# Optimization experiments

Measured on AMD Instinct MI355X. Metric: run time of the kernel, lower is better.

Reference implementation:

```python
"""Hybrid diffusion / flow-matching backbone: one inference step of DEPTH=4 trunk layers.

Each layer is one sandwich-normalised, adaLN-modulated mixer sub-layer:
  h = RMSNorm_pre(x) * (1 + scale) + shift        (shift, scale, gate = Linear(SiLU(cond)))
  x = x + gate * RMSNorm_post(Mixer(h))
Even layers: one combined input projection -> [2-D neighbourhood attention heads | multi-head latent
attention heads | SiLU gate paths]; gated head-group outputs are concatenated into one output projection.
Odd layers: differential attention over the full width with a SiLU gate path, one output projection.
Context tokens (cond = c_ctx) read only context tokens; latent tokens (cond = c) read their latent keys
(window for neighbourhood heads, all latents for MLA / differential heads) plus all cached context keys
in one softmax. Latent tokens form a grid of width GRID_W; context has no position.

Inputs:
  x_prompt       (BATCH, SEQ, D_MODEL)            context tokens of new requests
  x_sample       (DEC_BATCH, DEC_SEQ, D_MODEL)    noisy latent tokens
  cache_na_k     (DEC_BATCH, N_EVEN, PAST_LEN, NA_HEADS, NA_DIM)
  cache_na_v     (DEC_BATCH, N_EVEN, PAST_LEN, NA_HEADS, NA_DIM)
  cache_mla_ckv  (DEC_BATCH, N_EVEN, PAST_LEN, MLA_KV_LORA)   normalised compressed KV latent
  cache_mla_kpe  (DEC_BATCH, N_EVEN, PAST_LEN, MLA_ROPE)      decoupled key (context: unrotated)
  cache_diff_k   (DEC_BATCH, N_ODD, PAST_LEN, DIFF_HEADS, 2*DIFF_D)
  cache_diff_v   (DEC_BATCH, N_ODD, PAST_LEN, DIFF_HEADS, 2*DIFF_D)
  c (DEC_BATCH, D_MODEL), c_ctx (D_MODEL,), then weights.
Output tuple:
  (y_prompt (BATCH, SEQ, D_MODEL), y_sample (DEC_BATCH, DEC_SEQ, D_MODEL),
   new_na_k, new_na_v, new_mla_ckv, new_mla_kpe, new_diff_k, new_diff_v)
  where the new_* arrays have the cache layouts above with leading dim BATCH and length SEQ.
"""
import math
import jax, jax.numpy as jnp
from jax import lax
import numpy as np

D_MODEL = 2048
BATCH = 32
SEQ = 256
DEPTH = 4
DEC_BATCH = 8
DEC_SEQ = 2048
PAST_LEN = 512

GRID_W = 64
WIN_R = 8
WIN_C = 16
Q_BLOCK = 128
EPS = 1e-6
ROPE_BASE = 10000.0
N_EVEN = (DEPTH + 1) // 2
N_ODD = DEPTH // 2
NA_DIM = 128
NA_WIDTH = D_MODEL // 2
NA_HEADS = NA_WIDTH // NA_DIM
MLA_NOPE = 128
MLA_ROPE = 64
MLA_V = 128
MLA_WIDTH = D_MODEL // 2
MLA_HEADS = MLA_WIDTH // MLA_V
MLA_Q_LORA = D_MODEL // 4
MLA_KV_LORA = D_MODEL // 8
EVEN_SPLITS = (NA_WIDTH, NA_WIDTH, NA_WIDTH, NA_WIDTH, MLA_Q_LORA, MLA_KV_LORA, MLA_ROPE, MLA_WIDTH)
EVEN_IN = 4 * NA_WIDTH + MLA_Q_LORA + MLA_KV_LORA + MLA_ROPE + MLA_WIDTH
DIFF_HEADS = 8
DIFF_D = D_MODEL // (2 * DIFF_HEADS)
DIFF_WIDTH = 2 * DIFF_HEADS * DIFF_D
ODD_IN = 4 * DIFF_WIDTH
NA_SCALE = NA_DIM ** -0.5
MLA_SCALE = (MLA_NOPE + MLA_ROPE) ** -0.5
DIFF_SCALE = DIFF_D ** -0.5


def _split(x, sizes):
    out, start = [], 0
    for s in sizes:
        out.append(x[..., start:start + s])
        start += s
    return out


def rmsnorm(x, g):
    x32 = x.astype(jnp.float32)
    y = x32 * lax.rsqrt(jnp.mean(x32 * x32, axis=-1, keepdims=True) + EPS)
    return (y * g.astype(jnp.float32)).astype(x.dtype)


def modulation(cond, w_ada, b_ada):
    ada = (jax.nn.silu(cond) @ w_ada + b_ada)[:, None, :]
    return jnp.split(ada, 3, axis=-1)


def rope_1d(x, pos):
    half = x.shape[-1] // 2
    inv = ROPE_BASE ** (-jnp.arange(half, dtype=jnp.float32) / half)
    ang = pos.astype(jnp.float32)[:, None] * inv[None, :]
    cos = jnp.cos(ang)[:, None, :]
    sin = jnp.sin(ang)[:, None, :]
    x1 = x[..., :half].astype(jnp.float32)
    x2 = x[..., half:].astype(jnp.float32)
    return jnp.concatenate([x1 * cos - x2 * sin, x2 * cos + x1 * sin], axis=-1).astype(x.dtype)


def axial_rope(x, rows, cols):
    a = x.shape[-1] // 2
    return jnp.concatenate([rope_1d(x[..., :a], rows), rope_1d(x[..., a:], cols)], axis=-1)


def dense_attention(q, k, v, scale):
    B, Sq, H, d = q.shape
    nb = Sq // Q_BLOCK
    qb = q.reshape(B, nb, Q_BLOCK, H, d).transpose(1, 0, 2, 3, 4)

    def block(q_blk):
        s = jnp.einsum('bqhd,bkhd->bhqk', q_blk, k).astype(jnp.float32) * scale
        p = jax.nn.softmax(s, axis=-1).astype(v.dtype)
        return jnp.einsum('bhqk,bkhd->bqhd', p, v)

    o = lax.map(block, qb)
    return o.transpose(1, 0, 2, 3, 4).reshape(B, Sq, H, v.shape[-1])


def na_tables(rows):
    wr = min(WIN_R, rows)
    r = np.arange(rows)
    c = np.arange(GRID_W)
    rs = np.clip(r - wr // 2, 0, rows - wr)
    cs = np.clip(c - WIN_C // 2, 0, GRID_W - WIN_C)
    kr = rs[:, None] + np.arange(wr)[None, :]
    kc = cs[:, None] + np.arange(WIN_C)[None, :]
    key_idx = kr[:, None, :, None] * GRID_W + kc[None, :, None, :]
    dr = kr - r[:, None]
    dc = kc - c[:, None]
    bias_idx = (dr[:, None, :, None] + WIN_R - 1) * (2 * WIN_C - 1) + (dc[None, :, None, :] + WIN_C - 1)
    K = wr * WIN_C
    return (jnp.asarray(key_idx.reshape(rows, GRID_W, K), dtype=jnp.int32),
            jnp.asarray(bias_idx.reshape(rows, GRID_W, K), dtype=jnp.int32))


def na_latent(q, k, v, k_ctx, v_ctx, rpb):
    B, S, H, d = q.shape
    rows = S // GRID_W
    key_idx, bias_idx = na_tables(rows)
    rpb_flat = rpb.reshape(H, -1)
    qr = q.reshape(B, rows, GRID_W, H, d).transpose(1, 0, 2, 3, 4)

    def row_block(args):
        q_blk, kidx, bidx = args
        k_win = k[:, kidx]
        v_win = v[:, kidx]
        bias = rpb_flat[:, bidx].astype(jnp.float32)
        s_win = jnp.einsum('bqhd,bqkhd->bhqk', q_blk, k_win).astype(jnp.float32) * NA_SCALE + bias[None]
        s_ctx = jnp.einsum('bqhd,bkhd->bhqk', q_blk, k_ctx).astype(jnp.float32) * NA_SCALE
        p = jax.nn.softmax(jnp.concatenate([s_win, s_ctx], axis=-1), axis=-1).astype(v.dtype)
        K = kidx.shape[-1]
        return (jnp.einsum('bhqk,bqkhd->bqhd', p[..., :K], v_win)
                + jnp.einsum('bhqk,bkhd->bqhd', p[..., K:], v_ctx))

    o = lax.map(row_block, (qr, key_idx, bias_idx))
    return o.transpose(1, 0, 2, 3, 4).reshape(B, S, H, d)


def even_project(h, w_in, g_q, w_uq, g_kv):
    B, S, _ = h.shape
    qa, ka, va, ga, cq, ckv_raw, kpe, gb = _split(h @ w_in, EVEN_SPLITS)
    heads = lambda t: t.reshape(B, S, NA_HEADS, NA_DIM)
    q_mla = (rmsnorm(cq, g_q) @ w_uq).reshape(B, S, MLA_HEADS, MLA_NOPE + MLA_ROPE)
    ckv = rmsnorm(ckv_raw, g_kv)
    return heads(qa), heads(ka), heads(va), ga, q_mla, ckv, kpe, gb


def mla_kv(ckv, kpe, w_ukv):
    B, S, _ = ckv.shape
    kv = (ckv @ w_ukv).reshape(B, S, MLA_HEADS, MLA_NOPE + MLA_V)
    k = jnp.concatenate([kv[..., :MLA_NOPE],
                         jnp.broadcast_to(kpe[:, :, None, :], (B, S, MLA_HEADS, MLA_ROPE))], axis=-1)
    return k, kv[..., MLA_NOPE:]


def even_merge(oa, ga, ob, gb, w_out):
    B, S = ga.shape[:2]
    y = jnp.concatenate([oa.reshape(B, S, -1) * jax.nn.silu(ga),
                         ob.reshape(B, S, -1) * jax.nn.silu(gb)], axis=-1)
    return y @ w_out


def even_context(h, w_in, w_out, g_q, w_uq, g_kv, w_ukv):
    qa, ka, va, ga, q_mla, ckv, kpe, gb = even_project(h, w_in, g_q, w_uq, g_kv)
    oa = dense_attention(qa, ka, va, NA_SCALE)
    kb, vb = mla_kv(ckv, kpe, w_ukv)
    ob = dense_attention(q_mla, kb, vb, MLA_SCALE)
    return even_merge(oa, ga, ob, gb, w_out), (ka, va, ckv, kpe)


def even_latent(h, ctx_k, ctx_v, ctx_ckv, ctx_kpe, rows, cols, w_in, w_out, rpb, g_q, w_uq, g_kv, w_ukv):
    qa, ka, va, ga, q_mla, ckv, kpe, gb = even_project(h, w_in, g_q, w_uq, g_kv)
    oa = na_latent(qa, ka, va, ctx_k, ctx_v, rpb)
    q_mla = jnp.concatenate([q_mla[..., :MLA_NOPE], axial_rope(q_mla[..., MLA_NOPE:], rows, cols)], axis=-1)
    kpe = axial_rope(kpe[:, :, None, :], rows, cols)[:, :, 0, :]
    kb_lat, vb_lat = mla_kv(ckv, kpe, w_ukv)
    kb_ctx, vb_ctx = mla_kv(ctx_ckv, ctx_kpe, w_ukv)
    ob = dense_attention(q_mla, jnp.concatenate([kb_ctx, kb_lat], axis=1),
                         jnp.concatenate([vb_ctx, vb_lat], axis=1), MLA_SCALE)
    return even_merge(oa, ga, ob, gb, w_out)


def odd_project(h, w_in):
    B, S, _ = h.shape
    q, k, v, g = jnp.split(h @ w_in, 4, axis=-1)
    q = q.reshape(B, S, DIFF_HEADS, 2, DIFF_D)
    k = k.reshape(B, S, DIFF_HEADS, 2, DIFF_D)
    v = v.reshape(B, S, DIFF_HEADS, 2 * DIFF_D)
    return q, k, v, g


def diff_rope(t, rows, cols):
    B, S = t.shape[:2]
    return axial_rope(t.reshape(B, S, 2 * DIFF_HEADS, DIFF_D), rows, cols).reshape(B, S, DIFF_HEADS, 2, DIFF_D)


def diff_attend(q, k, v, g, lam_params, g_sub, lam_init, w_out):
    B, S = q.shape[:2]
    o1 = dense_attention(q[..., 0, :], k[..., 0, :], v, DIFF_SCALE)
    o2 = dense_attention(q[..., 1, :], k[..., 1, :], v, DIFF_SCALE)
    lp = lam_params.astype(jnp.float32)
    lam = jnp.exp(jnp.sum(lp[0] * lp[1])) - jnp.exp(jnp.sum(lp[2] * lp[3])) + lam_init
    o = rmsnorm(o1 - lam.astype(o1.dtype) * o2, g_sub) * (1.0 - lam_init)
    return (o.reshape(B, S, -1) * jax.nn.silu(g)) @ w_out


def odd_context(h, w_in, w_out, lam_params, g_sub, lam_init):
    B, S, _ = h.shape
    q, k, v, g = odd_project(h, w_in)
    y = diff_attend(q, k, v, g, lam_params, g_sub, lam_init, w_out)
    return y, (k.reshape(B, S, DIFF_HEADS, 2 * DIFF_D), v)


def odd_latent(h, ctx_k, ctx_v, rows, cols, w_in, w_out, lam_params, g_sub, lam_init):
    B, L = ctx_k.shape[:2]
    q, k, v, g = odd_project(h, w_in)
    q = diff_rope(q, rows, cols)
    k = diff_rope(k, rows, cols)
    k_all = jnp.concatenate([ctx_k.reshape(B, L, DIFF_HEADS, 2, DIFF_D), k], axis=1)
    v_all = jnp.concatenate([ctx_v, v], axis=1)
    return diff_attend(q, k_all, v_all, g, lam_params, g_sub, lam_init, w_out)


def setup_inputs(seed: int = 0) -> dict:
    key = jax.random.key(seed)
    ks = jax.random.split(key, 32)
    nrm = lambda k, shape, s: jax.random.normal(k, shape, jnp.float32) * s
    D = D_MODEL
    return {
        'x_prompt': nrm(ks[0], (BATCH, SEQ, D), 1.0),
        'x_sample': nrm(ks[1], (DEC_BATCH, DEC_SEQ, D), 1.0),
        'cache_na_k': nrm(ks[2], (DEC_BATCH, N_EVEN, PAST_LEN, NA_HEADS, NA_DIM), 1.0),
        'cache_na_v': nrm(ks[3], (DEC_BATCH, N_EVEN, PAST_LEN, NA_HEADS, NA_DIM), 1.0),
        'cache_mla_ckv': nrm(ks[4], (DEC_BATCH, N_EVEN, PAST_LEN, MLA_KV_LORA), 1.0),
        'cache_mla_kpe': nrm(ks[5], (DEC_BATCH, N_EVEN, PAST_LEN, MLA_ROPE), 1.0),
        'cache_diff_k': nrm(ks[6], (DEC_BATCH, N_ODD, PAST_LEN, DIFF_HEADS, 2 * DIFF_D), 1.0),
        'cache_diff_v': nrm(ks[7], (DEC_BATCH, N_ODD, PAST_LEN, DIFF_HEADS, 2 * DIFF_D), 1.0),
        'c': nrm(ks[8], (DEC_BATCH, D), 1.0),
        'c_ctx': nrm(ks[9], (D,), 1.0),
        'w_ada': nrm(ks[10], (DEPTH, D, 3 * D), 0.5 * D ** -0.5),
        'b_ada': nrm(ks[11], (DEPTH, 3 * D), 0.01),
        'g_pre': 1.0 + nrm(ks[12], (DEPTH, D), 0.01),
        'g_post': 1.0 + nrm(ks[13], (DEPTH, D), 0.01),
        'w_in_even': nrm(ks[14], (N_EVEN, D, EVEN_IN), D ** -0.5),
        'w_out_even': nrm(ks[15], (N_EVEN, NA_WIDTH + MLA_WIDTH, D), (NA_WIDTH + MLA_WIDTH) ** -0.5),
        'na_rpb': nrm(ks[16], (N_EVEN, NA_HEADS, 2 * WIN_R - 1, 2 * WIN_C - 1), 0.1),
        'mla_g_q': 1.0 + nrm(ks[17], (N_EVEN, MLA_Q_LORA), 0.01),
        'mla_w_uq': nrm(ks[18], (N_EVEN, MLA_Q_LORA, MLA_HEADS * (MLA_NOPE + MLA_ROPE)), MLA_Q_LORA ** -0.5),
        'mla_g_kv': 1.0 + nrm(ks[19], (N_EVEN, MLA_KV_LORA), 0.01),
        'mla_w_ukv': nrm(ks[20], (N_EVEN, MLA_KV_LORA, MLA_HEADS * (MLA_NOPE + MLA_V)), MLA_KV_LORA ** -0.5),
        'w_in_odd': nrm(ks[21], (N_ODD, D, ODD_IN), D ** -0.5),
        'w_out_odd': nrm(ks[22], (N_ODD, DIFF_WIDTH, D), DIFF_WIDTH ** -0.5),
        'diff_lambda': nrm(ks[23], (N_ODD, 4, DIFF_D), 0.1),
        'diff_g': 1.0 + nrm(ks[24], (N_ODD, 2 * DIFF_D), 0.01),
    }


def reference(x_prompt, x_sample, cache_na_k, cache_na_v, cache_mla_ckv, cache_mla_kpe, cache_diff_k,
              cache_diff_v, c, c_ctx, w_ada, b_ada, g_pre, g_post, w_in_even, w_out_even, na_rpb,
              mla_g_q, mla_w_uq, mla_g_kv, mla_w_ukv, w_in_odd, w_out_odd, diff_lambda, diff_g):
    S = x_sample.shape[1]
    t = jnp.arange(S)
    rows = t // GRID_W
    cols = t % GRID_W
    xp, xs = x_prompt, x_sample
    na_k, na_v, mla_ckv, mla_kpe, diff_k, diff_v = [], [], [], [], [], []
    for l in range(DEPTH):
        i = l // 2
        sh_p, sc_p, gt_p = modulation(c_ctx[None, :], w_ada[l], b_ada[l])
        sh_s, sc_s, gt_s = modulation(c, w_ada[l], b_ada[l])
        hp = rmsnorm(xp, g_pre[l]) * (1.0 + sc_p) + sh_p
        hs = rmsnorm(xs, g_pre[l]) * (1.0 + sc_s) + sh_s
        if l % 2 == 0:
            yp, (ka, va, ckv, kpe) = even_context(hp, w_in_even[i], w_out_even[i], mla_g_q[i], mla_w_uq[i],
                                                  mla_g_kv[i], mla_w_ukv[i])
            na_k.append(ka)
            na_v.append(va)
            mla_ckv.append(ckv)
            mla_kpe.append(kpe)
            ys = even_latent(hs, cache_na_k[:, i], cache_na_v[:, i], cache_mla_ckv[:, i], cache_mla_kpe[:, i],
                             rows, cols, w_in_even[i], w_out_even[i], na_rpb[i], mla_g_q[i], mla_w_uq[i],
                             mla_g_kv[i], mla_w_ukv[i])
        else:
            lam_init = 0.8 - 0.6 * math.exp(-0.3 * l)
            yp, (kd, vd) = odd_context(hp, w_in_odd[i], w_out_odd[i], diff_lambda[i], diff_g[i], lam_init)
            diff_k.append(kd)
            diff_v.append(vd)
            ys = odd_latent(hs, cache_diff_k[:, i], cache_diff_v[:, i], rows, cols, w_in_odd[i], w_out_odd[i],
                            diff_lambda[i], diff_g[i], lam_init)
        xp = xp + gt_p * rmsnorm(yp, g_post[l])
        xs = xs + gt_s * rmsnorm(ys, g_post[l])
    return (xp, xs, jnp.stack(na_k, axis=1), jnp.stack(na_v, axis=1), jnp.stack(mla_ckv, axis=1),
            jnp.stack(mla_kpe, axis=1), jnp.stack(diff_k, axis=1), jnp.stack(diff_v, axis=1))
```

## Files before the change

kernel.hip:

```cpp
#include <hip/hip_runtime.h>
#include <hip/hip_cooperative_groups.h>
#include <cstdio>
#include <cstdint>
namespace cg = cooperative_groups;

#define DI __device__ __forceinline__
typedef unsigned short bfu;
using bf16x8 = __attribute__((ext_vector_type(8))) short;
using s16x4  = __attribute__((ext_vector_type(4))) short;
using f32x16 = __attribute__((ext_vector_type(16))) float;
using f32x4  = __attribute__((ext_vector_type(4))) float;
using u32x4  = __attribute__((ext_vector_type(4))) unsigned;
using u32x2  = __attribute__((ext_vector_type(2))) unsigned;
typedef __bf16 bf2_t __attribute__((ext_vector_type(2)));
typedef float f2_t __attribute__((ext_vector_type(2)));

constexpr int D = 2048, TP = 8192, TS = 16384, T = 24576, TALL = 28672;
constexpr int EVEN_IN = 5952, ODD_IN = 8192;
constexpr float EPS = 1e-6f;
constexpr float LOG2E = 1.4426950408889634f;
constexpr float LOG2_ROPE = 13.287712379549449f;

constexpr size_t OUT_YP = 0, OUT_YS = 16777216, OUT_NAK = 50331648, OUT_NAV = 67108864, OUT_CKV = 83886080,
                 OUT_KPE = 88080384, OUT_DK = 89128960, OUT_DV = 122683392;

constexpr size_t al256(size_t x) { return (x + 255) / 256 * 256; }
constexpr size_t WS_WT_IN_E = 0;
constexpr int EVEN_PAD = 6144;
constexpr size_t WS_WT_IN_O = WS_WT_IN_E + al256((size_t)2 * EVEN_PAD * D * 2);
constexpr size_t WS_WT_OUT_E = WS_WT_IN_O + al256((size_t)2 * ODD_IN * D * 2);
constexpr size_t WS_WT_OUT_O = WS_WT_OUT_E + al256((size_t)2 * D * D * 2);
constexpr size_t WS_WT_UQ = WS_WT_OUT_O + al256((size_t)2 * D * D * 2);
constexpr size_t WS_WT_UKV = WS_WT_UQ + al256((size_t)2 * 1536 * 512 * 2);
constexpr size_t WS_C_NAK = WS_WT_UKV + al256((size_t)2 * 2048 * 256 * 2);
constexpr size_t WS_C_NAV = WS_C_NAK + al256((size_t)8 * 2 * 512 * 1024 * 2);
constexpr size_t WS_C_DK = WS_C_NAV + al256((size_t)8 * 2 * 512 * 1024 * 2);
constexpr size_t WS_C_DV = WS_C_DK + al256((size_t)8 * 2 * 512 * 2048 * 2);
constexpr size_t WS_MODP = WS_C_DV + al256((size_t)8 * 2 * 512 * 2048 * 2);
constexpr size_t WS_HBUF = WS_MODP + al256((size_t)4 * 4 * 9 * 6144 * 4);
constexpr size_t WS_CQN = WS_HBUF;
constexpr size_t WS_CKVN = WS_HBUF + al256((size_t)T * 512 * 2);
constexpr size_t WS_PBUF = WS_HBUF + al256((size_t)T * D * 2);
constexpr size_t WS_YBUF = WS_PBUF;
constexpr size_t WS_QM = WS_PBUF + al256((size_t)T * EVEN_IN * 2);
constexpr size_t WS_KMLA = WS_QM + al256((size_t)T * 1536 * 2);
constexpr size_t WS_VMLA = WS_KMLA + al256((size_t)TALL * 1536 * 2);
constexpr size_t WS_END_EVEN = WS_VMLA + al256((size_t)TALL * 1024 * 2);
constexpr size_t WS_SCR = WS_PBUF + al256((size_t)T * ODD_IN * 2);
constexpr size_t WS_END_ODD = WS_SCR + (size_t)1024 * 131072;
constexpr size_t WS_NEED = WS_END_EVEN > WS_END_ODD ? WS_END_EVEN : WS_END_ODD;

struct Params {
  const float* in[25];
  float* out;
  char* ws;
  int lo, hi;
};

DI unsigned cvtpk(float lo, float hi) {
  f2_t v = {lo, hi};
  bf2_t b = __builtin_convertvector(v, bf2_t);
  return __builtin_bit_cast(unsigned, b);
}
DI bfu f2bf(float x) { return (bfu)(cvtpk(x, 0.f) & 0xffffu); }
DI float bf2f(bfu b) { return __uint_as_float(((unsigned)b) << 16); }
DI float bflo(unsigned u) { return __uint_as_float(u << 16); }
DI float bfhi(unsigned u) { return __uint_as_float(u & 0xffff0000u); }
DI int opaque(int x) { asm volatile("" : "+v"(x)); return x; }
DI int crow(int r, int hi) { return (r & 3) + 8 * (r >> 2) + 4 * hi; }
DI float silu(float x) { return x / (1.f + __expf(-x)); }
DI f32x16 mfma(bf16x8 a, bf16x8 b, f32x16 c) { return __builtin_amdgcn_mfma_f32_32x32x16_bf16(a, b, c, 0, 0, 0); }
DI float wave_sum(float v) {
#pragma unroll
  for (int o = 32; o >= 1; o >>= 1) v += __shfl_xor(v, o);
  return v;
}
DI float block_sum(float v, float* red, int tid) {
  v = wave_sum(v);
  __syncthreads();
  if ((tid & 63) == 0) red[tid >> 6] = v;
  __syncthreads();
  const int hb = (tid >> 8) * 4;
  return red[hb] + red[hb + 1] + red[hb + 2] + red[hb + 3];
}
DI float modval(const Params& p, int l, int r, int n) {
  const float* mp = (const float*)(p.ws + WS_MODP);
  float s = p.in[11][l * 6144 + n];
#pragma unroll
  for (int ks = 0; ks < 4; ++ks) s += mp[((size_t)(ks * 4 + l) * 9 + r) * 6144 + n];
  return s;
}

DI void prep_mod_item(const Params& p, int item, char* lds) {
  const int tid = opaque(threadIdx.x), lane = tid & 63, wid = tid >> 6;
  const int ks = item & 3, cgp = (item >> 2) % 24, l = item / 96;
  float* scond = (float*)lds;
  float* red = (float*)(lds + 18432);
  for (int idx = tid; idx < 9 * 512; idx += 512) {
    int r = idx >> 9, kk = idx & 511;
    float cv = r < 8 ? p.in[8][r * 2048 + ks * 512 + kk] : p.in[9][ks * 512 + kk];
    scond[idx] = silu(cv);
  }
  __syncthreads();
  const float* W = p.in[10] + ((size_t)l * 2048 + ks * 512 + wid * 64) * 6144 + cgp * 256 + lane * 4;
  float acc[9][4];
#pragma unroll
  for (int r = 0; r < 9; ++r) { acc[r][0] = 0; acc[r][1] = 0; acc[r][2] = 0; acc[r][3] = 0; }
  for (int kk = 0; kk < 64; kk += 4) {
    f32x4 w[4];
#pragma unroll
    for (int u = 0; u < 4; ++u) w[u] = *(const f32x4*)(W + (size_t)(kk + u) * 6144);
#pragma unroll
    for (int u = 0; u < 4; ++u) {
#pragma unroll
      for (int r = 0; r < 9; ++r) {
        float s = scond[r * 512 + wid * 64 + kk + u];
        acc[r][0] += s * w[u][0]; acc[r][1] += s * w[u][1]; acc[r][2] += s * w[u][2]; acc[r][3] += s * w[u][3];
      }
    }
  }
#pragma unroll
  for (int r = 0; r < 9; ++r) {
    f32x4 v = {acc[r][0], acc[r][1], acc[r][2], acc[r][3]};
    *(f32x4*)(red + (wid * 9 + r) * 256 + lane * 4) = v;
  }
  __syncthreads();
  float* mp = (float*)(p.ws + WS_MODP);
  for (int idx = tid; idx < 9 * 256; idx += 512) {
    int r = idx >> 8, cc = idx & 255;
    float s = 0.f;
#pragma unroll
    for (int w = 0; w < 8; ++w) s += red[(w * 9 + r) * 256 + cc];
    mp[((size_t)(ks * 4 + l) * 9 + r) * 6144 + cgp * 256 + cc] = s;
  }
  __syncthreads();
}

DI int swap45(int n) { return (n & ~0x30) | ((n & 0x10) << 1) | ((n & 0x20) >> 1); }

DI void prep_transpose_tile(const float* __restrict__ src, bfu* __restrict__ dst, int K, int N, int k0, int n0, char* lds, int tid) {
  float* tl = (float*)lds + (tid >> 8) * (64 * 65);
  const int t4 = tid & 255;
#pragma unroll
  for (int i = 0; i < 4; ++i) {
    int kr = (t4 >> 4) + 16 * i, nc = (t4 & 15) * 4;
    f32x4 v = *(const f32x4*)(src + (size_t)(k0 + kr) * N + n0 + nc);
    tl[kr * 65 + nc + 0] = v[0]; tl[kr * 65 + nc + 1] = v[1]; tl[kr * 65 + nc + 2] = v[2]; tl[kr * 65 + nc + 3] = v[3];
  }
  __syncthreads();
  {
    int n = t4 >> 2, kseg = (t4 & 3) * 16;
    unsigned w[8];
#pragma unroll
    for (int e = 0; e < 8; ++e) w[e] = cvtpk(tl[(kseg + 2 * e) * 65 + n], tl[(kseg + 2 * e + 1) * 65 + n]);
    u32x4 a = {w[0], w[1], w[2], w[3]}, b = {w[4], w[5], w[6], w[7]};
    bfu* d = dst + (size_t)swap45(n0 + n) * K + k0 + kseg;
    *(u32x4*)d = a; *(u32x4*)(d + 8) = b;
  }
  __syncthreads();
}

DI void phase_prep(const Params& p, char* lds) {
  constexpr int N_MOD = 384, N_TR_L = 9440, N_TRP = N_TR_L, N_CV = 1536;
  for (int item = blockIdx.x; item < N_MOD + N_TRP + N_CV; item += gridDim.x) {
    if (item < N_MOD) { prep_mod_item(p, item, lds); continue; }
    const int tid = opaque(threadIdx.x);
    int it = item - N_MOD;
    if (it < N_TRP) {
      int tl = it * 2 + (tid >> 8);
      int i = tl / N_TR_L, r = tl % N_TR_L;
      const float* src; bfu* dst; int K, N;
      if (r < 2976) { src = p.in[14] + (size_t)i * 2048 * EVEN_IN; dst = (bfu*)(p.ws + WS_WT_IN_E) + (size_t)i * EVEN_PAD * 2048; K = 2048; N = EVEN_IN; }
      else if ((r -= 2976) < 1024) { src = p.in[15] + (size_t)i * 2048 * 2048; dst = (bfu*)(p.ws + WS_WT_OUT_E) + (size_t)i * 2048 * 2048; K = 2048; N = 2048; }
      else if ((r -= 1024) < 192) { src = p.in[18] + (size_t)i * 512 * 1536; dst = (bfu*)(p.ws + WS_WT_UQ) + (size_t)i * 1536 * 512; K = 512; N = 1536; }
      else if ((r -= 192) < 128) { src = p.in[20] + (size_t)i * 256 * 2048; dst = (bfu*)(p.ws + WS_WT_UKV) + (size_t)i * 2048 * 256; K = 256; N = 2048; }
      else if ((r -= 128) < 4096) { src = p.in[21] + (size_t)i * 2048 * ODD_IN; dst = (bfu*)(p.ws + WS_WT_IN_O) + (size_t)i * ODD_IN * 2048; K = 2048; N = ODD_IN; }
      else { r -= 4096; src = p.in[22] + (size_t)i * 2048 * 2048; dst = (bfu*)(p.ws + WS_WT_OUT_O) + (size_t)i * 2048 * 2048; K = 2048; N = 2048; }
      int nN = N / 64;
      int kt = r / nN, nt = r % nN;
      prep_transpose_tile(src, dst, K, N, kt * 64, nt * 64, lds, tid);
      continue;
    }
    it -= N_TRP;
    {
      size_t ch = (size_t)it * 4096;
      const float* src; bfu* dst;
      if (ch < 1048576) { src = p.in[2]; dst = (bfu*)(p.ws + WS_C_NAK); }
      else if ((ch -= 1048576) < 1048576) { src = p.in[3]; dst = (bfu*)(p.ws + WS_C_NAV); }
      else if ((ch -= 1048576) < 2097152) { src = p.in[6]; dst = (bfu*)(p.ws + WS_C_DK); }
      else { ch -= 2097152; src = p.in[7]; dst = (bfu*)(p.ws + WS_C_DV); }
#pragma unroll
      for (int u = 0; u < 8; ++u) {
        size_t c = ch + u * 512 + tid;
        f32x4 a = *(const f32x4*)(src + c * 8), b = *(const f32x4*)(src + c * 8 + 4);
        u32x4 w = {cvtpk(a[0], a[1]), cvtpk(a[2], a[3]), cvtpk(b[0], b[1]), cvtpk(b[2], b[3])};
        *(u32x4*)(dst + c * 8) = w;
      }
    }
  }
}

DI void phase_rows(const Params& p, int kind, int l, char* lds) {
  float* red = (float*)lds;
  const int tid = opaque(threadIdx.x), col = (tid & 255) * 8;
  const int rows_per = ((T / 2 + gridDim.x - 1) / gridDim.x) * 2;
  const int t_begin = blockIdx.x * rows_per;
  const int t_end = min(T, t_begin + rows_per);
  const int ln = kind == 0 ? 0 : l + 1;
  const bool do_h = ln < 4;
  int cur_r = -1;
  float sc[8], sh[8], gp[8], gate[8], gpo[8];
  bfu* hbuf = (bfu*)(p.ws + WS_HBUF);
  const float* ybuf = (const float*)(p.ws + WS_YBUF);
  for (int tt = t_begin; tt < t_end; tt += 2) {
    const int t = tt + (tid >> 8);
    const int r = t < TP ? 8 : (t - TP) >> 11;
    if (r != cur_r) {
      cur_r = r;
#pragma unroll
      for (int e = 0; e < 8; ++e) {
        if (do_h) {
          sh[e] = modval(p, ln, r, col + e);
          sc[e] = 1.f + modval(p, ln, r, 2048 + col + e);
          gp[e] = p.in[12][ln * 2048 + col + e];
        }
        if (kind == 1) {
          gate[e] = modval(p, l, r, 4096 + col + e);
          gpo[e] = p.in[13][l * 2048 + col + e];
        }
      }
    }
    const float* xin = (kind == 0 || l == 0) ? (t < TP ? p.in[0] + (size_t)t * D : p.in[1] + (size_t)(t - TP) * D) : p.out + (size_t)t * D;
    float x[8];
    { f32x4 a = *(const f32x4*)(xin + col), b = *(const f32x4*)(xin + col + 4);
      x[0] = a[0]; x[1] = a[1]; x[2] = a[2]; x[3] = a[3]; x[4] = b[0]; x[5] = b[1]; x[6] = b[2]; x[7] = b[3]; }
    if (kind == 1) {
      float y[8];
      { f32x4 a = *(const f32x4*)(ybuf + (size_t)t * D + col), b = *(const f32x4*)(ybuf + (size_t)t * D + col + 4);
        y[0] = a[0]; y[1] = a[1]; y[2] = a[2]; y[3] = a[3]; y[4] = b[0]; y[5] = b[1]; y[6] = b[2]; y[7] = b[3]; }
      float ss = 0;
#pragma unroll
      for (int e = 0; e < 8; ++e) ss += y[e] * y[e];
      ss = block_sum(ss, red, tid);
      float rstd = rsqrtf(ss * (1.f / 2048.f) + EPS);
#pragma unroll
      for (int e = 0; e < 8; ++e) x[e] = x[e] + gate[e] * (y[e] * rstd * gpo[e]);
      f32x4 a = {x[0], x[1], x[2], x[3]}, b = {x[4], x[5], x[6], x[7]};
      *(f32x4*)(p.out + (size_t)t * D + col) = a; *(f32x4*)(p.out + (size_t)t * D + col + 4) = b;
    }
    if (do_h) {
      float ss = 0;
#pragma unroll
      for (int e = 0; e < 8; ++e) ss += x[e] * x[e];
      ss = block_sum(ss, red, tid);
      float rstd = rsqrtf(ss * (1.f / 2048.f) + EPS);
      float h[8];
#pragma unroll
      for (int e = 0; e < 8; ++e) h[e] = x[e] * rstd * gp[e] * sc[e] + sh[e];
      u32x4 w = {cvtpk(h[0], h[1]), cvtpk(h[2], h[3]), cvtpk(h[4], h[5]), cvtpk(h[6], h[7])};
      *(u32x4*)(hbuf + (size_t)t * D + col) = w;
    }
  }
}

constexpr int GBM = 256, GBK = 64, GHALF = 128, GHT = GHALF * GBK;
enum { EPI_E1 = 0, EPI_O1 = 1, EPI_QM = 2, EPI_KV = 3, EPI_Y = 4 };

DI int lds_byte(int r, int c) {
  int st = (r >> 4) * 2 + (c >> 5), rr = r & 15, cc = c & 31, ob = rr * 64 + cc * 2;
  return st * 1024 + (ob ^ (((ob >> 9) & 1) << 5));
}
DI void stage_rc(int b, int& R, int& C) {
  int st = b / 1024, sb = b % 1024, swz = sb ^ (((sb >> 9) & 1) << 5);
  R = (st >> 1) * 16 + swz / 64; C = (st & 1) * 32 + (swz % 64) / 2;
}

template <int EPI>
DI void gemm256(const Params& p, const bfu* __restrict__ A, const bfu* __restrict__ Bt, const int K, const int brow, const int bcol,
                const int li, char* lds) {
  const int tid = opaque(threadIdx.x);
  bfu* shm = (bfu*)lds;
#define SA(b, h) (shm + ((b) * 2 + (h)) * GHT)
#define SB(b, h) (shm + (4 + (b) * 2 + (h)) * GHT)
#define STAGE(P_, BASE, br, kt) do { long _g = (long)(br) * K + (long)(kt) * GBK;                          \
    for (int _i = 0; _i < 2; ++_i) { int _b = tid * 16 + _i * 8192; int _r, _c; stage_rc(_b, _r, _c);      \
      __builtin_amdgcn_global_load_lds((const unsigned*)(BASE + _g + (long)_r * K + _c),                    \
        (__attribute__((address_space(3))) unsigned*)((char*)(P_) + _b), 16, 0, 0); } } while (0)
#define LDA(dst, b, h) for (int m = 0; m < 4; ++m) for (int k = 0; k < 2; ++k)                              \
    dst[m][k] = *reinterpret_cast<const bf16x8*>((char*)SA(b, h) + lds_byte(wr * 64 + m * 16 + fr, k * 32 + fq * 8))
#define LDB(dst, b, h) for (int n = 0; n < 2; ++n) for (int k = 0; k < 2; ++k)                              \
    dst[n][k] = *reinterpret_cast<const bf16x8*>((char*)SB(b, h) + lds_byte(wc * 32 + n * 16 + fr, k * 32 + fq * 8))
#define MMA(ai, bj, At_, Bt_) do { __builtin_amdgcn_s_setprio(1);                                            \
    for (int m = 0; m < 4; ++m) for (int n = 0; n < 2; ++n) for (int k = 0; k < 2; ++k)                      \
      acc[ai][bj][m][n] = __builtin_amdgcn_mfma_f32_16x16x32_bf16(At_[m][k], Bt_[n][k], acc[ai][bj][m][n], 0, 0, 0); \
    __builtin_amdgcn_s_setprio(0); } while (0)
#define WAIT_V(n) asm volatile("s_waitcnt vmcnt(" #n ")" ::: "memory")
#define WAIT_L(n) asm volatile("s_waitcnt lgkmcnt(" #n ")" ::: "memory")
#define BAR __builtin_amdgcn_s_barrier()
#define SCHED __builtin_amdgcn_sched_barrier(0)
  const int wid = tid >> 6, lane = tid & 63, wr = wid >> 2, wc = wid & 3, fr = lane & 15, fq = lane >> 4;
  f32x4 acc[2][2][4][2];
#pragma unroll
  for (int a_ = 0; a_ < 2; ++a_)
#pragma unroll
    for (int b_ = 0; b_ < 2; ++b_)
#pragma unroll
      for (int m = 0; m < 4; ++m)
#pragma unroll
        for (int n = 0; n < 2; ++n) { acc[a_][b_][m][n][0] = 0.f; acc[a_][b_][m][n][1] = 0.f; acc[a_][b_][m][n][2] = 0.f; acc[a_][b_][m][n][3] = 0.f; }
  bf16x8 At[4][2], B0[2][2], B1[2][2];
  const int nt = K / GBK;
  WAIT_V(0); BAR;
  STAGE(SB(0, 0), Bt, bcol, 0); STAGE(SA(0, 0), A, brow, 0);
  STAGE(SB(0, 1), Bt, bcol + GHALF, 0); STAGE(SA(0, 1), A, brow + GHALF, 0);
  if (wr == 1) BAR;
  WAIT_V(4); BAR;
  STAGE(SB(1, 0), Bt, bcol, 1); STAGE(SA(1, 0), A, brow, 1); STAGE(SB(1, 1), Bt, bcol + GHALF, 1);
  WAIT_V(6); BAR;
  for (int t = 0; t < nt - 2; t += 2) {
    LDB(B0, 0, 0); SCHED; LDA(At, 0, 0); STAGE(SA(1, 1), A, brow + GHALF, t + 1);
    WAIT_L(8); BAR; WAIT_L(0); MMA(0, 0, At, B0); BAR; SCHED;
    LDB(B1, 0, 1); STAGE(SB(0, 0), Bt, bcol, t + 2);
    BAR; WAIT_L(0); MMA(0, 1, At, B1); BAR;
    LDA(At, 0, 1); STAGE(SA(0, 0), A, brow, t + 2);
    BAR; WAIT_L(0); MMA(1, 0, At, B0); BAR; SCHED;
    STAGE(SB(0, 1), Bt, bcol + GHALF, t + 2);
    WAIT_V(6); BAR; MMA(1, 1, At, B1); BAR;
    LDB(B0, 1, 0); SCHED; LDA(At, 1, 0); STAGE(SA(0, 1), A, brow + GHALF, t + 2);
    WAIT_L(8); BAR; WAIT_L(0); MMA(0, 0, At, B0); BAR; SCHED;
    LDB(B1, 1, 1); STAGE(SB(1, 0), Bt, bcol, t + 3);
    BAR; WAIT_L(0); MMA(0, 1, At, B1); BAR;
    LDA(At, 1, 1); STAGE(SA(1, 0), A, brow, t + 3);
    BAR; WAIT_L(0); MMA(1, 0, At, B0); BAR; SCHED;
    STAGE(SB(1, 1), Bt, bcol + GHALF, t + 3);
    WAIT_V(6); BAR; MMA(1, 1, At, B1); BAR;
  }
  { LDB(B0, 0, 0); LDA(At, 0, 0); STAGE(SA(1, 1), A, brow + GHALF, nt - 1);
    BAR; WAIT_L(0); MMA(0, 0, At, B0); BAR;
    LDB(B1, 0, 1); BAR; WAIT_L(0); MMA(0, 1, At, B1); BAR;
    LDA(At, 0, 1); WAIT_V(4); BAR; WAIT_L(0); MMA(1, 0, At, B0); MMA(1, 1, At, B1); BAR; }
  { LDB(B0, 1, 0); LDA(At, 1, 0); WAIT_V(2); BAR; WAIT_L(0); MMA(0, 0, At, B0); BAR;
    LDB(B1, 1, 1); WAIT_V(0); BAR; WAIT_L(0); MMA(0, 1, At, B1); BAR;
    LDA(At, 1, 1); BAR; WAIT_L(0); MMA(1, 0, At, B0); MMA(1, 1, At, B1); BAR; }
  if (wr == 0) BAR;
#undef SA
#undef SB
#undef STAGE
#undef LDA
#undef LDB
#undef MMA
#undef WAIT_V
#undef WAIT_L
#undef BAR
#undef SCHED

  const int jr = (wc & 1) * 16 + fr;
  if constexpr (EPI == EPI_O1) {
    if (brow >= TP && bcol < 4096) {
      const float inv = exp2f(-(float)jr * (LOG2_ROPE / 32.f));
      const bool colrope = (wc >> 1) & 1;
#pragma unroll
      for (int ai = 0; ai < 2; ++ai)
#pragma unroll
        for (int m = 0; m < 4; ++m)
#pragma unroll
          for (int j = 0; j < 4; ++j) {
            int row = brow + ai * 128 + wr * 64 + m * 16 + fq * 4 + j;
            int s = (row - TP) & 2047;
            float ang = (float)(colrope ? (s & 63) : (s >> 6)) * inv;
            float cs = __cosf(ang), sn = __sinf(ang);
#pragma unroll
            for (int bj = 0; bj < 2; ++bj) {
              float x1 = acc[ai][bj][m][0][j], x2 = acc[ai][bj][m][1][j];
              acc[ai][bj][m][0][j] = x1 * cs - x2 * sn;
              acc[ai][bj][m][1][j] = x2 * cs + x1 * sn;
            }
          }
    }
  }
#pragma unroll
  for (int ai = 0; ai < 2; ++ai)
#pragma unroll
    for (int bj = 0; bj < 2; ++bj)
#pragma unroll
      for (int n = 0; n < 2; ++n) {
        const int colg = bcol + bj * 128 + (wc >> 1) * 64 + n * 32 + (wc & 1) * 16;
        const int col = colg + fr;
#pragma unroll
        for (int m = 0; m < 4; ++m)
#pragma unroll
          for (int j = 0; j < 4; ++j) {
            const int row = brow + ai * 128 + wr * 64 + m * 16 + fq * 4 + j;
            const float v = acc[ai][bj][m][n][j];
            if constexpr (EPI == EPI_E1) {
              if (colg < EVEN_IN) {
                ((bfu*)(p.ws + WS_PBUF))[(size_t)row * EVEN_IN + col] = f2bf(v);
                if (brow < TP) {
                  size_t orow = (size_t)((row >> 8) * 2 + li) * 256 + (row & 255);
                  if (colg >= 1024 && colg < 2048) p.out[OUT_NAK + orow * 1024 + (col - 1024)] = v;
                  else if (colg >= 2048 && colg < 3072) p.out[OUT_NAV + orow * 1024 + (col - 2048)] = v;
                  else if (colg >= 4864 && colg < 4928) p.out[OUT_KPE + orow * 64 + (col - 4864)] = v;
                }
              }
            } else if constexpr (EPI == EPI_O1) {
              ((bfu*)(p.ws + WS_PBUF))[(size_t)row * ODD_IN + col] = f2bf(v);
              if (brow < TP) {
                size_t orow = (size_t)((row >> 8) * 2 + li) * 256 + (row & 255);
                if (colg >= 2048 && colg < 4096) p.out[OUT_DK + orow * 2048 + (col - 2048)] = v;
                else if (colg >= 4096 && colg < 6144) p.out[OUT_DV + orow * 2048 + (col - 4096)] = v;
              }
            } else if constexpr (EPI == EPI_QM) {
              ((bfu*)(p.ws + WS_QM))[(size_t)row * 1536 + col] = f2bf(v);
            } else if constexpr (EPI == EPI_KV) {
              int hd = col >> 8, jj = col & 255;
              if (jj < 128) ((bfu*)(p.ws + WS_KMLA))[(size_t)row * 1536 + hd * 192 + jj] = f2bf(v);
              else ((bfu*)(p.ws + WS_VMLA))[(size_t)row * 1024 + hd * 128 + (jj - 128)] = f2bf(v);
            } else {
              ((float*)(p.ws + WS_YBUF))[(size_t)row * D + col] = v;
            }
          }
      }
}

DI int tile_id(int it) {
  const int G = gridDim.x;
  const int pb = (G & 7) == 0 ? (blockIdx.x & 7) * (G >> 3) + (blockIdx.x >> 3) : blockIdx.x;
  return it * G + pb;
}
DI void tile_mn(int id, int nN, int& m, int& n) {
  int grp = id / (8 * nN), rem = id % (8 * nN);
  m = grp * 8 + (rem & 7); n = rem >> 3;
}

DI void phase_mid(const Params& p, int li) {
  const int tid = opaque(threadIdx.x), lane = tid & 63, wid = tid >> 6;
  const bfu* P = (const bfu*)(p.ws + WS_PBUF);
  bfu* cqn = (bfu*)(p.ws + WS_CQN);
  bfu* ckvn = (bfu*)(p.ws + WS_CKVN);
  bfu* kmla = (bfu*)(p.ws + WS_KMLA);
  const float* gq = p.in[17] + li * 512;
  const float* gkv = p.in[19] + li * 256;
  for (int t = blockIdx.x * 8 + wid; t < TALL; t += gridDim.x * 8) {
    float kp;
    if (t < T) {
      const bfu* Pr = P + (size_t)t * EVEN_IN;
      {
        u32x4 w = *(const u32x4*)(Pr + 4096 + lane * 8);
        float v[8] = {bflo(w[0]), bfhi(w[0]), bflo(w[1]), bfhi(w[1]), bflo(w[2]), bfhi(w[2]), bflo(w[3]), bfhi(w[3])};
        float ss = 0;
#pragma unroll
        for (int e = 0; e < 8; ++e) ss += v[e] * v[e];
        ss = wave_sum(ss);
        float rstd = rsqrtf(ss * (1.f / 512.f) + EPS);
#pragma unroll
        for (int e = 0; e < 8; ++e) v[e] = v[e] * rstd * gq[lane * 8 + e];
        u32x4 o = {cvtpk(v[0], v[1]), cvtpk(v[2], v[3]), cvtpk(v[4], v[5]), cvtpk(v[6], v[7])};
        *(u32x4*)(cqn + (size_t)t * 512 + lane * 8) = o;
      }
      {
        u32x2 w = *(const u32x2*)(Pr + 4608 + lane * 4);
        float v[4] = {bflo(w[0]), bfhi(w[0]), bflo(w[1]), bfhi(w[1])};
        float ss = v[0] * v[0] + v[1] * v[1] + v[2] * v[2] + v[3] * v[3];
        ss = wave_sum(ss);
        float rstd = rsqrtf(ss * (1.f / 256.f) + EPS);
#pragma unroll
        for (int e = 0; e < 4; ++e) v[e] = v[e] * rstd * gkv[lane * 4 + e];
        u32x2 o = {cvtpk(v[0], v[1]), cvtpk(v[2], v[3])};
        *(u32x2*)(ckvn + (size_t)t * 256 + lane * 4) = o;
        if (t < TP) {
          size_t orow = (size_t)((t >> 8) * 2 + li) * 256 + (t & 255);
          f32x4 f = {v[0], v[1], v[2], v[3]};
          *(f32x4*)(p.out + OUT_CKV + orow * 256 + lane * 4) = f;
        }
      }
      kp = bf2f(Pr[4864 + lane]);
      if (t >= TP) {
        int s = (t - TP) & 2047;
        float pos = (float)(lane < 32 ? (s >> 6) : (s & 63));
        int jj = lane & 15;
        float inv = exp2f(-(float)jj * (LOG2_ROPE / 16.f));
        float ang = pos * inv;
        float cs = __cosf(ang), sn = __sinf(ang);
        float pv = __shfl_xor(kp, 16);
        kp = (lane & 16) ? (kp * cs + pv * sn) : (kp * cs - pv * sn);
      }
    } else {
      int ci = t - T;
      int b = ci >> 9, j = ci & 511;
      size_t crow_ = (size_t)(b * 2 + li) * 512 + j;
      f32x4 f = *(const f32x4*)(p.in[4] + crow_ * 256 + lane * 4);
      u32x2 o = {cvtpk(f[0], f[1]), cvtpk(f[2], f[3])};
      *(u32x2*)(ckvn + (size_t)t * 256 + lane * 4) = o;
      kp = p.in[5][crow_ * 64 + lane];
    }
    bfu kb = f2bf(kp);
#pragma unroll
    for (int hd = 0; hd < 8; ++hd) kmla[(size_t)t * 1536 + hd * 192 + 128 + lane] = kb;
  }
}

struct Seg { const bfu* K; const bfu* V; int ldk, ldv, n; };
constexpr int ATT_KB = 24576, ATT_VB = 16384, ATT_BUF = ATT_KB + ATT_VB;
constexpr int ATT_BIAS_OFF = 2 * ATT_BUF;
constexpr int ATT_TR_ROW = 132;

template <int DQK>
DI void attn_issue(const int tid, const bfu* __restrict__ Kp, const bfu* __restrict__ Vp, int ldk, int ldv, char* buf) {
  constexpr int KROWB = DQK * 2;
#pragma unroll
  for (int i = 0; i < DQK / 64; ++i) {
    int bb = i * 8192 + tid * 16, row = bb / KROWB, cpos = (bb % KROWB) >> 4, c = cpos ^ (row & 7);
    __builtin_amdgcn_global_load_lds((const unsigned*)(Kp + (size_t)row * ldk + c * 8),
                                     (__attribute__((address_space(3))) unsigned*)(buf + bb), 16, 0, 0);
  }
#pragma unroll
  for (int i = 0; i < 2; ++i) {
    int bb = i * 8192 + tid * 16, row = bb >> 8, cpos = (bb & 255) >> 4, c = cpos ^ ((row & 3) << 2);
    __builtin_amdgcn_global_load_lds((const unsigned*)(Vp + (size_t)row * ldv + c * 8),
                                     (__attribute__((address_space(3))) unsigned*)(buf + ATT_KB + bb), 16, 0, 0);
  }
}

template <int DQK, bool NA, bool ROPEQ>
DI void attn_core(const int tid, f32x16* o, const bfu* __restrict__ Qrow, const Seg& s0, const Seg& s1, float C, char* lds,
                  int gr, int gc, int kr0, float prow, float pcol) {
  constexpr int KROWB = DQK * 2;
  constexpr int ND = DQK / 16;
  const int lane = tid & 63, r32 = lane & 31, hh = lane >> 5;
  const float* sbias = (const float*)(lds + ATT_BIAS_OFF);
  const int nt0 = s0.n >> 6, ntile = nt0 + (s1.n >> 6);
  __syncthreads();
  attn_issue<DQK>(tid, s0.K, s0.V, s0.ldk, s0.ldv, lds);
  bf16x8 qr[ND];
#pragma unroll
  for (int d0 = 0; d0 < ND; ++d0) qr[d0] = *(const bf16x8*)(Qrow + d0 * 16);
  if constexpr (ROPEQ) {
#pragma unroll
    for (int pr = 0; pr < 2; ++pr) {
      float pos = pr == 0 ? prow : pcol;
      bf16x8 a = qr[8 + 2 * pr], b = qr[9 + 2 * pr];
      float xa[8], xb[8];
#pragma unroll
      for (int e = 0; e < 8; ++e) {
        float inv = exp2f(-(float)(8 * hh + e) * (LOG2_ROPE / 16.f));
        float ang = pos * inv;
        float cs = __cosf(ang), sn = __sinf(ang);
        float x1 = bf2f((bfu)a[e]), x2 = bf2f((bfu)b[e]);
        xa[e] = x1 * cs - x2 * sn; xb[e] = x2 * cs + x1 * sn;
      }
      u32x4 wa = {cvtpk(xa[0], xa[1]), cvtpk(xa[2], xa[3]), cvtpk(xa[4], xa[5]), cvtpk(xa[6], xa[7])};
      u32x4 wb = {cvtpk(xb[0], xb[1]), cvtpk(xb[2], xb[3]), cvtpk(xb[4], xb[5]), cvtpk(xb[6], xb[7])};
      qr[8 + 2 * pr] = __builtin_bit_cast(bf16x8, wa); qr[9 + 2 * pr] = __builtin_bit_cast(bf16x8, wb);
    }
  }
#pragma unroll
  for (int d = 0; d < 4; ++d)
#pragma unroll
    for (int r = 0; r < 16; ++r) o[d][r] = 0.f;
  float m = -1e30f, l = 0.f;
  const int rs = min(max(gr - 4, 0), 24), cs_ = min(max(gc - 8, 0), 48);
  int kad[4];
#pragma unroll
  for (int q = 0; q < 4; ++q) kad[q] = r32 * KROWB + (((q * 2 + hh) ^ (r32 & 7)) << 4);
  const int q_ = (lane & 15) >> 2;
  int vad[4];
#pragma unroll
  for (int d = 0; d < 4; ++d) vad[d] = ATT_KB + (hh * 4 + q_) * 256 + ((d ^ q_) << 6) + (16 * ((lane >> 4) & 1) + 4 * (lane & 3)) * 2;
  for (int j = 0; j < ntile; ++j) {
    asm volatile("s_waitcnt vmcnt(0)" ::: "memory");
    __builtin_amdgcn_s_barrier();
    if (j + 1 < ntile) {
      const int jn = j + 1;
      const bool in0 = jn < nt0;
      const bfu* Kp = in0 ? s0.K + (size_t)(jn * 64) * s0.ldk : s1.K + (size_t)((jn - nt0) * 64) * s1.ldk;
      const bfu* Vp = in0 ? s0.V + (size_t)(jn * 64) * s0.ldv : s1.V + (size_t)((jn - nt0) * 64) * s1.ldv;
      attn_issue<DQK>(tid, Kp, Vp, in0 ? s0.ldk : s1.ldk, in0 ? s0.ldv : s1.ldv, lds + (jn & 1) * ATT_BUF);
    }
    const char* buf = lds + (j & 1) * ATT_BUF;
    f32x16 p0, p1;
#pragma unroll
    for (int r = 0; r < 16; ++r) { p0[r] = 0.f; p1[r] = 0.f; }
#pragma unroll
    for (int d0 = 0; d0 < ND; ++d0) {
      bf16x8 k0 = *(const bf16x8*)(buf + kad[d0 & 3] + (d0 >> 2) * 128);
      bf16x8 k1 = *(const bf16x8*)(buf + kad[d0 & 3] + (d0 >> 2) * 128 + 32 * KROWB);
      p0 = mfma(k0, qr[d0], p0);
      p1 = mfma(k1, qr[d0], p1);
    }
    if (NA && j >= nt0) {
      const int kr = kr0 + (j - nt0);
      const bool rowok = (kr >= rs) && (kr < rs + 8);
      const int brow = (kr - gr + 7) * 31 - gc + 15;
#pragma unroll
      for (int r = 0; r < 16; ++r) {
        int kc0 = crow(r, hh), kc1 = 32 + kc0;
        bool ok0 = rowok && (kc0 >= cs_) && (kc0 < cs_ + 16);
        bool ok1 = rowok && (kc1 >= cs_) && (kc1 < cs_ + 16);
        float b0 = sbias[ok0 ? brow + kc0 : 0], b1 = sbias[ok1 ? brow + kc1 : 0];
        p0[r] = ok0 ? p0[r] * C + b0 : -1e30f;
        p1[r] = ok1 ? p1[r] * C + b1 : -1e30f;
      }
    } else {
#pragma unroll
      for (int r = 0; r < 16; ++r) { p0[r] *= C; p1[r] *= C; }
    }
    float mx = p0[0];
#pragma unroll
    for (int r = 1; r < 16; ++r) mx = fmaxf(mx, p0[r]);
#pragma unroll
    for (int r = 0; r < 16; ++r) mx = fmaxf(mx, p1[r]);
    mx = fmaxf(mx, __shfl_xor(mx, 32));
    const float mn = fmaxf(m, mx);
    const float alpha = __builtin_amdgcn_exp2f(m - mn);
    m = mn;
    float ps = 0.f;
#pragma unroll
    for (int r = 0; r < 16; ++r) { p0[r] = __builtin_amdgcn_exp2f(p0[r] - mn); ps += p0[r]; }
#pragma unroll
    for (int r = 0; r < 16; ++r) { p1[r] = __builtin_amdgcn_exp2f(p1[r] - mn); ps += p1[r]; }
    ps += __shfl_xor(ps, 32);
    l = l * alpha + ps;
    if (__any(alpha != 1.f)) {
#pragma unroll
      for (int d = 0; d < 4; ++d)
#pragma unroll
        for (int r = 0; r < 16; ++r) o[d][r] *= alpha;
    }
    bf16x8 pa[4];
    {
      u32x4 w0 = {cvtpk(p0[0], p0[1]), cvtpk(p0[2], p0[3]), cvtpk(p0[4], p0[5]), cvtpk(p0[6], p0[7])};
      u32x4 w1 = {cvtpk(p0[8], p0[9]), cvtpk(p0[10], p0[11]), cvtpk(p0[12], p0[13]), cvtpk(p0[14], p0[15])};
      u32x4 w2 = {cvtpk(p1[0], p1[1]), cvtpk(p1[2], p1[3]), cvtpk(p1[4], p1[5]), cvtpk(p1[6], p1[7])};
      u32x4 w3 = {cvtpk(p1[8], p1[9]), cvtpk(p1[10], p1[11]), cvtpk(p1[12], p1[13]), cvtpk(p1[14], p1[15])};
      pa[0] = __builtin_bit_cast(bf16x8, w0); pa[1] = __builtin_bit_cast(bf16x8, w1);
      pa[2] = __builtin_bit_cast(bf16x8, w2); pa[3] = __builtin_bit_cast(bf16x8, w3);
    }
#pragma unroll
    for (int d = 0; d < 4; ++d) {
#pragma unroll
      for (int s = 0; s < 4; ++s) {
        s16x4 lo = __builtin_amdgcn_ds_read_tr16_b64_v4i16((s16x4 __attribute__((address_space(3)))*)(buf + vad[d] + (16 * s) * 256));
        s16x4 hi = __builtin_amdgcn_ds_read_tr16_b64_v4i16((s16x4 __attribute__((address_space(3)))*)(buf + vad[d] + (16 * s + 8) * 256));
        bf16x8 vb = {lo[0], lo[1], lo[2], lo[3], hi[0], hi[1], hi[2], hi[3]};
        o[d] = mfma(vb, pa[s], o[d]);
      }
    }
  }
  const float linv = 1.f / l;
#pragma unroll
  for (int d = 0; d < 4; ++d)
#pragma unroll
    for (int r = 0; r < 16; ++r) o[d][r] *= linv;
}

DI float* tr_stage(const int tid, const f32x16* o, char* lds) {
  const int lane = tid & 63, wid = tid >> 6, r32 = lane & 31, hh = lane >> 5;
  float* tr = (float*)lds + wid * (32 * ATT_TR_ROW);
  __syncthreads();
#pragma unroll
  for (int d = 0; d < 4; ++d)
#pragma unroll
    for (int g = 0; g < 4; ++g) {
      f32x4 v = {o[d][4 * g], o[d][4 * g + 1], o[d][4 * g + 2], o[d][4 * g + 3]};
      *(f32x4*)(tr + r32 * ATT_TR_ROW + d * 32 + 8 * g + 4 * hh) = v;
    }
  return tr;
}

DI void store_gated(const int tid, const Params& p, const f32x16* o, int t0, int gcol, int ocol, char* lds) {
  const int lane = tid & 63, wid = tid >> 6;
  const bfu* P = (const bfu*)(p.ws + WS_PBUF);
  bfu* O = (bfu*)(p.ws + WS_HBUF);
  const float* tr = tr_stage(tid, o, lds);
  for (int rr = 0; rr < 32; ++rr) {
    size_t t = (size_t)(t0 + wid * 32 + rr);
    f2_t v = *(const f2_t*)(tr + rr * ATT_TR_ROW + lane * 2);
    unsigned g = *(const unsigned*)(P + t * EVEN_IN + gcol + lane * 2);
    *(unsigned*)(O + t * D + ocol + lane * 2) = cvtpk(v[0] * silu(bflo(g)), v[1] * silu(bfhi(g)));
  }
}

DI void phase_attn_even(const Params& p, int li, char* lds) {
  const bfu* P = (const bfu*)(p.ws + WS_PBUF);
  const bfu* Qm = (const bfu*)(p.ws + WS_QM);
  const bfu* Km = (const bfu*)(p.ws + WS_KMLA);
  const bfu* Vm = (const bfu*)(p.ws + WS_VMLA);
  const bfu* cnk = (const bfu*)(p.ws + WS_C_NAK);
  const bfu* cnv = (const bfu*)(p.ws + WS_C_NAV);
  const float CM = 0.07216878364870322f * LOG2E;
  const float CN = 0.08838834764831845f * LOG2E;
  int item = blockIdx.x;
  for (; item < 512; item += gridDim.x) {
    const int tid = opaque(threadIdx.x), lane = tid & 63, wid = tid >> 6, r32 = lane & 31, hh = lane >> 5;
    f32x16 o[4];
    int b = item >> 6, hd = (item >> 3) & 7, qb = item & 7;
    int t0 = TP + b * 2048 + qb * 256;
    int trow = t0 + wid * 32 + r32;
    int s = qb * 256 + wid * 32 + r32;
    Seg s0 = {Km + (size_t)(T + b * 512) * 1536 + hd * 192, Vm + (size_t)(T + b * 512) * 1024 + hd * 128, 1536, 1024, 512};
    Seg s1 = {Km + (size_t)(TP + b * 2048) * 1536 + hd * 192, Vm + (size_t)(TP + b * 2048) * 1024 + hd * 128, 1536, 1024, 2048};
    attn_core<192, false, true>(tid, o, Qm + (size_t)trow * 1536 + hd * 192 + hh * 8, s0, s1, CM, lds, 0, 0, 0, (float)(s >> 6), (float)(s & 63));
    store_gated(tid, p, o, t0, 4928 + hd * 128, 1024 + hd * 128, lds);
  }
  for (; item < 1024; item += gridDim.x) {
    const int tid = opaque(threadIdx.x), lane = tid & 63, wid = tid >> 6, r32 = lane & 31, hh = lane >> 5;
    const int it = item - 512;
    f32x16 o[4];
    int b = it >> 6, hd = (it >> 3) & 7, qb = it & 7;
    int t0 = TP + b * 2048 + qb * 256;
    int trow = t0 + wid * 32 + r32;
    int qi = wid * 32 + r32;
    int gr = qb * 4 + (qi >> 6), gc = qi & 63;
    int kr0 = min(max(qb * 4 - 4, 0), 24);
    int kr1 = min(max(qb * 4 + 3 - 4, 0), 24) + 8;
    __syncthreads();
    float* sb = (float*)(lds + ATT_BIAS_OFF);
    for (int idx = tid; idx < 465; idx += 512) sb[idx] = p.in[16][(size_t)(li * 8 + hd) * 465 + idx] * LOG2E;
    Seg s0 = {cnk + (size_t)((b * 2 + li) * 512) * 1024 + hd * 128, cnv + (size_t)((b * 2 + li) * 512) * 1024 + hd * 128, 1024, 1024, 512};
    const bfu* Pl = P + (size_t)(TP + b * 2048 + kr0 * 64) * EVEN_IN;
    Seg s1 = {Pl + 1024 + hd * 128, Pl + 2048 + hd * 128, EVEN_IN, EVEN_IN, (kr1 - kr0) * 64};
    attn_core<128, true, false>(tid, o, P + (size_t)trow * EVEN_IN + hd * 128 + hh * 8, s0, s1, CN, lds, gr, gc, kr0, 0.f, 0.f);
    store_gated(tid, p, o, t0, 3072 + hd * 128, hd * 128, lds);
  }
  for (; item < 1280; item += gridDim.x) {
    const int tid = opaque(threadIdx.x), lane = tid & 63, wid = tid >> 6, r32 = lane & 31, hh = lane >> 5;
    const int it = item - 1024;
    f32x16 o[4];
    int b = it >> 3, hd = it & 7;
    int t0 = b * 256;
    int trow = t0 + wid * 32 + r32;
    Seg s0 = {Km + (size_t)(b * 256) * 1536 + hd * 192, Vm + (size_t)(b * 256) * 1024 + hd * 128, 1536, 1024, 256};
    Seg s1 = {s0.K, s0.V, 1536, 1024, 0};
    attn_core<192, false, false>(tid, o, Qm + (size_t)trow * 1536 + hd * 192 + hh * 8, s0, s1, CM, lds, 0, 0, 0, 0.f, 0.f);
    store_gated(tid, p, o, t0, 4928 + hd * 128, 1024 + hd * 128, lds);
  }
  for (; item < 1536; item += gridDim.x) {
    const int tid = opaque(threadIdx.x), lane = tid & 63, wid = tid >> 6, r32 = lane & 31, hh = lane >> 5;
    const int it = item - 1280;
    f32x16 o[4];
    int b = it >> 3, hd = it & 7;
    int t0 = b * 256;
    int trow = t0 + wid * 32 + r32;
    const bfu* Pb = P + (size_t)(b * 256) * EVEN_IN;
    Seg s0 = {Pb + 1024 + hd * 128, Pb + 2048 + hd * 128, EVEN_IN, EVEN_IN, 256};
    Seg s1 = {s0.K, s0.V, EVEN_IN, EVEN_IN, 0};
    attn_core<128, false, false>(tid, o, P + (size_t)trow * EVEN_IN + hd * 128 + hh * 8, s0, s1, CN, lds, 0, 0, 0, 0.f, 0.f);
    store_gated(tid, p, o, t0, 3072 + hd * 128, hd * 128, lds);
  }
}

DI void phase_attn_odd(const Params& p, int l, char* lds) {
  const int li = l >> 1;
  const bfu* P = (const bfu*)(p.ws + WS_PBUF);
  bfu* O = (bfu*)(p.ws + WS_HBUF);
  const bfu* cdk = (const bfu*)(p.ws + WS_C_DK);
  const bfu* cdv = (const bfu*)(p.ws + WS_C_DV);
  float* scr = (float*)(p.ws + WS_SCR) + (size_t)blockIdx.x * 65536;
  const float CD = 0.08838834764831845f * LOG2E;
  const float lam_init = 0.8f - 0.6f * expf(-0.3f * (float)l);
  float lam;
  {
    const float* lp = p.in[23] + li * 512;
    float s1 = 0.f, s2 = 0.f;
    for (int k = 0; k < 128; ++k) { s1 += lp[k] * lp[128 + k]; s2 += lp[256 + k] * lp[384 + k]; }
    lam = expf(s1) - expf(s2) + lam_init;
  }
  const float* gsub = p.in[24] + li * 256;
  for (int item = blockIdx.x; item < 768; item += gridDim.x) {
    const int tid = opaque(threadIdx.x), lane = tid & 63, wid = tid >> 6, r32 = lane & 31, hh = lane >> 5;
    int b, hd, t0; Seg s0, s1;
    if (item < 512) {
      b = item >> 6; hd = (item >> 3) & 7; int qb = item & 7;
      t0 = TP + b * 2048 + qb * 256;
      const bfu* Pl = P + (size_t)(TP + b * 2048) * ODD_IN;
      s0 = Seg{cdk + (size_t)((b * 2 + li) * 512) * 2048 + hd * 256, cdv + (size_t)((b * 2 + li) * 512) * 2048 + hd * 256, 2048, 2048, 512};
      s1 = Seg{Pl + 2048 + hd * 256, Pl + 4096 + hd * 256, ODD_IN, ODD_IN, 2048};
    } else {
      int it = item - 512;
      b = it >> 3; hd = it & 7;
      t0 = b * 256;
      const bfu* Pb = P + (size_t)(b * 256) * ODD_IN;
      s0 = Seg{Pb + 2048 + hd * 256, Pb + 4096 + hd * 256, ODD_IN, ODD_IN, 256};
      s1 = Seg{s0.K, s0.V, ODD_IN, ODD_IN, 0};
    }
    const int trow = t0 + wid * 32 + r32;
    float ssq = 0.f;
    for (int pass = 0; pass < 4; ++pass) {
      const int vh = pass >> 1, c = pass & 1;
      f32x16 o[4];
      Seg a0 = s0, a1 = s1;
      a0.K += c * 128; a1.K += c * 128; a0.V += vh * 128; a1.V += vh * 128;
      attn_core<128, false, false>(tid, o, P + (size_t)trow * ODD_IN + hd * 256 + c * 128 + hh * 8, a0, a1, CD, lds, 0, 0, 0, 0.f, 0.f);
      float* sc = scr + vh * 32768 + tid;
      if (c == 1) {
        float ss = 0.f;
#pragma unroll
        for (int d = 0; d < 4; ++d)
#pragma unroll
          for (int r = 0; r < 16; ++r) {
            float dd = sc[(d * 16 + r) * 512] - lam * o[d][r];
            o[d][r] = dd; ss += dd * dd;
          }
        ssq += ss;
      }
#pragma unroll
      for (int d = 0; d < 4; ++d)
#pragma unroll
        for (int r = 0; r < 16; ++r) sc[(d * 16 + r) * 512] = o[d][r];
    }
    ssq += __shfl_xor(ssq, 32);
    const float rstd = rsqrtf(ssq * (1.f / 256.f) + EPS) * (1.f - lam_init);
    for (int half = 0; half < 2; ++half) {
      f32x16 o[4];
      const float* sc = scr + half * 32768 + tid;
#pragma unroll
      for (int d = 0; d < 4; ++d)
#pragma unroll
        for (int r = 0; r < 16; ++r) o[d][r] = sc[(d * 16 + r) * 512] * rstd;
      const float* tr = tr_stage(tid, o, lds);
      const int colb = hd * 256 + half * 128 + lane * 2;
      const float g0 = gsub[half * 128 + lane * 2], g1 = gsub[half * 128 + lane * 2 + 1];
      for (int rr = 0; rr < 32; ++rr) {
        size_t t = (size_t)(t0 + wid * 32 + rr);
        f2_t v = *(const f2_t*)(tr + rr * ATT_TR_ROW + lane * 2);
        unsigned g = *(const unsigned*)(P + t * ODD_IN + 6144 + colb);
        *(unsigned*)(O + t * D + colb) = cvtpk(v[0] * g0 * silu(bflo(g)), v[1] * g1 * silu(bfhi(g)));
      }
    }
  }
}

#ifndef PM
#define PM 0xffff
#endif
template <int EPI>
DI void gemm_phase(const Params& p, const bfu* A, const bfu* Bt, int K, int nM, int nN, int li, char* lds) {
  const int ntiles = nM * nN;
  for (int it = 0; it * (int)gridDim.x < ntiles; ++it) {
    int id = tile_id(it);
    if (id >= ntiles) continue;
    int m, n; tile_mn(id, nN, m, n);
    gemm256<EPI>(p, A, Bt, K, m * 256, n * 256, li, lds);
  }
}

DI void run_phase(const Params& p, int ph, char* lds) {
  if (ph == 0) { if (PM & 1) phase_prep(p, lds); return; }
  if (ph == 1) { if (PM & 2) phase_rows(p, 0, 0, lds); return; }
  const int q = ph - 2, pair = q / 10, r = q % 10;
  const bfu* hbuf = (const bfu*)(p.ws + WS_HBUF);
  if (r < 6) {
    const int l = 2 * pair, li = pair;
    if (r == 0 && (PM & 4)) {
      gemm_phase<EPI_E1>(p, hbuf, (const bfu*)(p.ws + WS_WT_IN_E) + (size_t)li * EVEN_PAD * D, D, 96, 24, li, lds);
    } else if (r == 1 && (PM & 8)) {
      phase_mid(p, li);
    } else if (r == 2 && (PM & 16)) {
      gemm_phase<EPI_QM>(p, (const bfu*)(p.ws + WS_CQN), (const bfu*)(p.ws + WS_WT_UQ) + (size_t)li * 1536 * 512, 512, 96, 6, li, lds);
      gemm_phase<EPI_KV>(p, (const bfu*)(p.ws + WS_CKVN), (const bfu*)(p.ws + WS_WT_UKV) + (size_t)li * 2048 * 256, 256, 112, 8, li, lds);
    } else if (r == 3 && (PM & 32)) {
      phase_attn_even(p, li, lds);
    } else if (r == 4 && (PM & 64)) {
      gemm_phase<EPI_Y>(p, hbuf, (const bfu*)(p.ws + WS_WT_OUT_E) + (size_t)li * D * D, D, 96, 8, li, lds);
    } else if (r == 5 && (PM & 128)) {
      phase_rows(p, 1, l, lds);
    }
  } else {
    const int l = 2 * pair + 1, li = pair, k = r - 6;
    if (k == 0 && (PM & 256)) {
      gemm_phase<EPI_O1>(p, hbuf, (const bfu*)(p.ws + WS_WT_IN_O) + (size_t)li * ODD_IN * D, D, 96, 32, li, lds);
    } else if (k == 1 && (PM & 512)) {
      phase_attn_odd(p, l, lds);
    } else if (k == 2 && (PM & 1024)) {
      gemm_phase<EPI_Y>(p, hbuf, (const bfu*)(p.ws + WS_WT_OUT_O) + (size_t)li * D * D, D, 96, 8, li, lds);
    } else if (k == 3 && (PM & 2048)) {
      phase_rows(p, 1, l, lds);
    }
  }
}

constexpr int N_PHASES = 22;
constexpr int LDS_BYTES = 8 * 32 * ATT_TR_ROW * 4;

__global__ void __launch_bounds__(512, 2) fwd_megakernel(Params p) {
  __shared__ __attribute__((aligned(16))) char lds[LDS_BYTES];
  cg::grid_group grid = cg::this_grid();
  for (int ph = p.lo; ph < p.hi; ++ph) {
    run_phase(p, ph, lds);
    if (ph + 1 < p.hi) grid.sync();
  }
}

extern "C" void kernel_launch(void* const* d_in, const int* in_sizes, int n_in, void* d_out, int out_size, void* d_ws, size_t ws_size,
                              hipStream_t stream) {
  static int grid_blocks = 0;
  if (!grid_blocks) {
    int dev = 0, cus = 0, per_cu = 0;
    (void)hipGetDevice(&dev);
    (void)hipDeviceGetAttribute(&cus, hipDeviceAttributeMultiprocessorCount, dev);
    (void)hipOccupancyMaxActiveBlocksPerMultiprocessor(&per_cu, fwd_megakernel, 512, 0);
    if (per_cu < 1) per_cu = 1;
    per_cu = 1;
    grid_blocks = cus * per_cu;
    if (grid_blocks > 512) grid_blocks = 512;
  }
  if (n_in != 25 || ws_size < WS_NEED) {
    fprintf(stderr, "kernel_launch: bad n_in %d or ws_size %zu < %zu\n", n_in, ws_size, (size_t)WS_NEED);
    return;
  }
  Params p{};
  for (int i = 0; i < 25; ++i) p.in[i] = (const float*)d_in[i];
  p.out = (float*)d_out;
  p.ws = (char*)d_ws;
  p.lo = 0; p.hi = N_PHASES;
  void* args[] = {&p};
  hipError_t e = hipLaunchCooperativeKernel((void*)fwd_megakernel, dim3(grid_blocks), dim3(512), args, 0, stream);
  if (e != hipSuccess) fprintf(stderr, "cooperative launch failed: %s (grid %d)\n", hipGetErrorString(e), grid_blocks);
}
```

Baseline: 8.808 ms.

## Add hierarchical XCD grid barrier, triple-buffered attention pipeline, wave-per-row norms

Replaces the cooperative grid.sync between phases with a custom two-level barrier: blocks first meet per XCD, then one representative per XCD meets at a global counter, with a host memset to reset it. The attention core moves to triple-buffered K/V tiles, with half the waves lagging by one tile so PV and QK/softmax overlap. Softmax applies the scale after the max and packs the math into pairs. The row-norm phase gives each row to one wave with precomputed modulation vectors in LDS, so no block-wide reductions are needed. Work items are remapped per XCD for L2 locality, gate epilogues batch their loads, and an nrep/probe scaffold is added. The custom barrier carries correctness and timeout risk.

```diff
diff --git a/kernel.hip b/kernel.hip
--- a/kernel.hip
+++ b/kernel.hip
@@ -37,7 +37,8 @@
 constexpr size_t WS_C_DK = WS_C_NAV + al256((size_t)8 * 2 * 512 * 1024 * 2);
 constexpr size_t WS_C_DV = WS_C_DK + al256((size_t)8 * 2 * 512 * 2048 * 2);
 constexpr size_t WS_MODP = WS_C_DV + al256((size_t)8 * 2 * 512 * 2048 * 2);
-constexpr size_t WS_HBUF = WS_MODP + al256((size_t)4 * 4 * 9 * 6144 * 4);
+constexpr size_t WS_BAR = WS_MODP + al256((size_t)4 * 4 * 9 * 6144 * 4);
+constexpr size_t WS_HBUF = WS_BAR + 16384;
 constexpr size_t WS_CQN = WS_HBUF;
 constexpr size_t WS_CKVN = WS_HBUF + al256((size_t)T * 512 * 2);
 constexpr size_t WS_PBUF = WS_HBUF + al256((size_t)T * D * 2);
@@ -55,6 +56,7 @@
   float* out;
   char* ws;
   int lo, hi;
+  int nrep, pad;
 };
 
 DI unsigned cvtpk(float lo, float hi) {
@@ -68,8 +70,12 @@
 DI float bfhi(unsigned u) { return __uint_as_float(u & 0xffff0000u); }
 DI int opaque(int x) { asm volatile("" : "+v"(x)); return x; }
 DI int crow(int r, int hi) { return (r & 3) + 8 * (r >> 2) + 4 * hi; }
-DI float silu(float x) { return x / (1.f + __expf(-x)); }
+DI float silu(float x) { return x * __builtin_amdgcn_rcpf(1.f + __expf(-x)); }
 DI f32x16 mfma(bf16x8 a, bf16x8 b, f32x16 c) { return __builtin_amdgcn_mfma_f32_32x32x16_bf16(a, b, c, 0, 0, 0); }
+DI float xor32(float v) {
+  auto rr = __builtin_amdgcn_permlane32_swap(__float_as_uint(v), __float_as_uint(v), false, false);
+  return __uint_as_float((threadIdx.x & 32) ? rr[0] : rr[1]);
+}
 DI float wave_sum(float v) {
 #pragma unroll
   for (int o = 32; o >= 1; o >>= 1) v += __shfl_xor(v, o);
@@ -201,64 +207,68 @@
 }
 
 DI void phase_rows(const Params& p, int kind, int l, char* lds) {
-  float* red = (float*)lds;
-  const int tid = opaque(threadIdx.x), col = (tid & 255) * 8;
-  const int rows_per = ((T / 2 + gridDim.x - 1) / gridDim.x) * 2;
+  float* vA = (float*)lds; float* vSH = vA + 2048; float* vG = vSH + 2048;
+  const int tid = opaque(threadIdx.x), lane = tid & 63, wid = tid >> 6;
+  const int rows_per = ((T / 8 + gridDim.x - 1) / gridDim.x) * 8;
   const int t_begin = blockIdx.x * rows_per;
   const int t_end = min(T, t_begin + rows_per);
   const int ln = kind == 0 ? 0 : l + 1;
   const bool do_h = ln < 4;
   int cur_r = -1;
-  float sc[8], sh[8], gp[8], gate[8], gpo[8];
   bfu* hbuf = (bfu*)(p.ws + WS_HBUF);
   const float* ybuf = (const float*)(p.ws + WS_YBUF);
-  for (int tt = t_begin; tt < t_end; tt += 2) {
-    const int t = tt + (tid >> 8);
-    const int r = t < TP ? 8 : (t - TP) >> 11;
+  for (int base = t_begin; base < t_end; base += 8) {
+    const int r = base < TP ? 8 : (base - TP) >> 11;
     if (r != cur_r) {
       cur_r = r;
-#pragma unroll
-      for (int e = 0; e < 8; ++e) {
+      __syncthreads();
+#pragma unroll
+      for (int e = 0; e < 4; ++e) {
+        const int col = tid * 4 + e;
         if (do_h) {
-          sh[e] = modval(p, ln, r, col + e);
-          sc[e] = 1.f + modval(p, ln, r, 2048 + col + e);
-          gp[e] = p.in[12][ln * 2048 + col + e];
+          vSH[col] = modval(p, ln, r, col);
+          vA[col] = (1.f + modval(p, ln, r, 2048 + col)) * p.in[12][ln * 2048 + col];
         }
-        if (kind == 1) {
-          gate[e] = modval(p, l, r, 4096 + col + e);
-          gpo[e] = p.in[13][l * 2048 + col + e];
+        if (kind == 1) vG[col] = modval(p, l, r, 4096 + col) * p.in[13][l * 2048 + col];
+      }
+      __syncthreads();
+    }
+    const int t = base + wid;
+    if (t < t_end) {
+      const float* xin = (kind == 0 || l == 0) ? (t < TP ? p.in[0] + (size_t)t * D : p.in[1] + (size_t)(t - TP) * D) : p.out + (size_t)t * D;
+      f32x4 x[8];
+#pragma unroll
+      for (int i = 0; i < 8; ++i) x[i] = *(const f32x4*)(xin + i * 256 + lane * 4);
+      if (kind == 1) {
+        f32x4 y[8];
+#pragma unroll
+        for (int i = 0; i < 8; ++i) y[i] = *(const f32x4*)(ybuf + (size_t)t * D + i * 256 + lane * 4);
+        float ss = 0.f;
+#pragma unroll
+        for (int i = 0; i < 8; ++i) ss += y[i][0] * y[i][0] + y[i][1] * y[i][1] + y[i][2] * y[i][2] + y[i][3] * y[i][3];
+        ss = wave_sum(ss);
+        const float rstd = rsqrtf(ss * (1.f / 2048.f) + EPS);
+#pragma unroll
+        for (int i = 0; i < 8; ++i) {
+          f32x4 g = *(const f32x4*)(vG + i * 256 + lane * 4);
+          x[i][0] += g[0] * (y[i][0] * rstd); x[i][1] += g[1] * (y[i][1] * rstd);
+          x[i][2] += g[2] * (y[i][2] * rstd); x[i][3] += g[3] * (y[i][3] * rstd);
+          *(f32x4*)(p.out + (size_t)t * D + i * 256 + lane * 4) = x[i];
         }
       }
-    }
-    const float* xin = (kind == 0 || l == 0) ? (t < TP ? p.in[0] + (size_t)t * D : p.in[1] + (size_t)(t - TP) * D) : p.out + (size_t)t * D;
-    float x[8];
-    { f32x4 a = *(const f32x4*)(xin + col), b = *(const f32x4*)(xin + col + 4);
-      x[0] = a[0]; x[1] = a[1]; x[2] = a[2]; x[3] = a[3]; x[4] = b[0]; x[5] = b[1]; x[6] = b[2]; x[7] = b[3]; }
-    if (kind == 1) {
-      float y[8];
-      { f32x4 a = *(const f32x4*)(ybuf + (size_t)t * D + col), b = *(const f32x4*)(ybuf + (size_t)t * D + col + 4);
-        y[0] = a[0]; y[1] = a[1]; y[2] = a[2]; y[3] = a[3]; y[4] = b[0]; y[5] = b[1]; y[6] = b[2]; y[7] = b[3]; }
-      float ss = 0;
-#pragma unroll
-      for (int e = 0; e < 8; ++e) ss += y[e] * y[e];
-      ss = block_sum(ss, red, tid);
-      float rstd = rsqrtf(ss * (1.f / 2048.f) + EPS);
-#pragma unroll
-      for (int e = 0; e < 8; ++e) x[e] = x[e] + gate[e] * (y[e] * rstd * gpo[e]);
-      f32x4 a = {x[0], x[1], x[2], x[3]}, b = {x[4], x[5], x[6], x[7]};
-      *(f32x4*)(p.out + (size_t)t * D + col) = a; *(f32x4*)(p.out + (size_t)t * D + col + 4) = b;
-    }
-    if (do_h) {
-      float ss = 0;
-#pragma unroll
-      for (int e = 0; e < 8; ++e) ss += x[e] * x[e];
-      ss = block_sum(ss, red, tid);
-      float rstd = rsqrtf(ss * (1.f / 2048.f) + EPS);
-      float h[8];
-#pragma unroll
-      for (int e = 0; e < 8; ++e) h[e] = x[e] * rstd * gp[e] * sc[e] + sh[e];
-      u32x4 w = {cvtpk(h[0], h[1]), cvtpk(h[2], h[3]), cvtpk(h[4], h[5]), cvtpk(h[6], h[7])};
-      *(u32x4*)(hbuf + (size_t)t * D + col) = w;
+      if (do_h) {
+        float ss = 0.f;
+#pragma unroll
+        for (int i = 0; i < 8; ++i) ss += x[i][0] * x[i][0] + x[i][1] * x[i][1] + x[i][2] * x[i][2] + x[i][3] * x[i][3];
+        ss = wave_sum(ss);
+        const float rstd = rsqrtf(ss * (1.f / 2048.f) + EPS);
+#pragma unroll
+        for (int i = 0; i < 8; ++i) {
+          f32x4 a = *(const f32x4*)(vA + i * 256 + lane * 4), s = *(const f32x4*)(vSH + i * 256 + lane * 4);
+          u32x2 w = {cvtpk(x[i][0] * rstd * a[0] + s[0], x[i][1] * rstd * a[1] + s[1]), cvtpk(x[i][2] * rstd * a[2] + s[2], x[i][3] * rstd * a[3] + s[3])};
+          *(u32x2*)(hbuf + (size_t)t * D + i * 256 + lane * 4) = w;
+        }
+      }
     }
   }
 }
@@ -501,7 +511,7 @@
 
 struct Seg { const bfu* K; const bfu* V; int ldk, ldv, n; };
 constexpr int ATT_KB = 24576, ATT_VB = 16384, ATT_BUF = ATT_KB + ATT_VB;
-constexpr int ATT_BIAS_OFF = 2 * ATT_BUF;
+constexpr int ATT_BIAS_OFF = 3 * ATT_BUF;
 constexpr int ATT_TR_ROW = 132;
 
 template <int DQK>
@@ -527,10 +537,17 @@
   constexpr int KROWB = DQK * 2;
   constexpr int ND = DQK / 16;
   const int lane = tid & 63, r32 = lane & 31, hh = lane >> 5;
+  const bool lag = __builtin_amdgcn_readfirstlane(tid >> 8) != 0;
   const float* sbias = (const float*)(lds + ATT_BIAS_OFF);
   const int nt0 = s0.n >> 6, ntile = nt0 + (s1.n >> 6);
-  __syncthreads();
-  attn_issue<DQK>(tid, s0.K, s0.V, s0.ldk, s0.ldv, lds);
+  auto issue_tile = [&](int jt, int slot) {
+    const bool in0 = jt < nt0;
+    const bfu* Kp = in0 ? s0.K + (size_t)(jt * 64) * s0.ldk : s1.K + (size_t)((jt - nt0) * 64) * s1.ldk;
+    const bfu* Vp = in0 ? s0.V + (size_t)(jt * 64) * s0.ldv : s1.V + (size_t)((jt - nt0) * 64) * s1.ldv;
+    attn_issue<DQK>(tid, Kp, Vp, in0 ? s0.ldk : s1.ldk, in0 ? s0.ldv : s1.ldv, lds + slot * ATT_BUF);
+  };
+  __syncthreads();
+  issue_tile(0, 0);
   bf16x8 qr[ND];
 #pragma unroll
   for (int d0 = 0; d0 < ND; ++d0) qr[d0] = *(const bf16x8*)(Qrow + d0 * 16);
@@ -566,27 +583,28 @@
   int vad[4];
 #pragma unroll
   for (int d = 0; d < 4; ++d) vad[d] = ATT_KB + (hh * 4 + q_) * 256 + ((d ^ q_) << 6) + (16 * ((lane >> 4) & 1) + 4 * (lane & 3)) * 2;
-  for (int j = 0; j < ntile; ++j) {
-    asm volatile("s_waitcnt vmcnt(0)" ::: "memory");
-    __builtin_amdgcn_s_barrier();
-    if (j + 1 < ntile) {
-      const int jn = j + 1;
-      const bool in0 = jn < nt0;
-      const bfu* Kp = in0 ? s0.K + (size_t)(jn * 64) * s0.ldk : s1.K + (size_t)((jn - nt0) * 64) * s1.ldk;
-      const bfu* Vp = in0 ? s0.V + (size_t)(jn * 64) * s0.ldv : s1.V + (size_t)((jn - nt0) * 64) * s1.ldv;
-      attn_issue<DQK>(tid, Kp, Vp, in0 ? s0.ldk : s1.ldk, in0 ? s0.ldv : s1.ldv, lds + (jn & 1) * ATT_BUF);
-    }
-    const char* buf = lds + (j & 1) * ATT_BUF;
+
+  auto qk_sm = [&](bf16x8* pa, const char* buf, const int j) {
     f32x16 p0, p1;
 #pragma unroll
     for (int r = 0; r < 16; ++r) { p0[r] = 0.f; p1[r] = 0.f; }
 #pragma unroll
-    for (int d0 = 0; d0 < ND; ++d0) {
-      bf16x8 k0 = *(const bf16x8*)(buf + kad[d0 & 3] + (d0 >> 2) * 128);
-      bf16x8 k1 = *(const bf16x8*)(buf + kad[d0 & 3] + (d0 >> 2) * 128 + 32 * KROWB);
-      p0 = mfma(k0, qr[d0], p0);
-      p1 = mfma(k1, qr[d0], p1);
-    }
+    for (int hb = 0; hb < ND; hb += 4) {
+      bf16x8 k0[4], k1[4];
+#pragma unroll
+      for (int d = 0; d < 4; ++d) {
+        k0[d] = *(const bf16x8*)(buf + kad[d] + (hb >> 2) * 128);
+        k1[d] = *(const bf16x8*)(buf + kad[d] + (hb >> 2) * 128 + 32 * KROWB);
+      }
+      __builtin_amdgcn_sched_barrier(0);
+#pragma unroll
+      for (int d = 0; d < 4; ++d) {
+        p0 = mfma(k0[d], qr[hb + d], p0);
+        p1 = mfma(k1[d], qr[hb + d], p1);
+      }
+      __builtin_amdgcn_sched_barrier(0);
+    }
+    float mx;
     if (NA && j >= nt0) {
       const int kr = kr0 + (j - nt0);
       const bool rowok = (kr >= rs) && (kr < rs + 8);
@@ -600,25 +618,46 @@
         p0[r] = ok0 ? p0[r] * C + b0 : -1e30f;
         p1[r] = ok1 ? p1[r] * C + b1 : -1e30f;
       }
+      mx = p0[0];
+#pragma unroll
+      for (int r = 1; r < 16; ++r) mx = fmaxf(mx, p0[r]);
+#pragma unroll
+      for (int r = 0; r < 16; ++r) mx = fmaxf(mx, p1[r]);
+      mx = fmaxf(mx, xor32(mx));
     } else {
-#pragma unroll
-      for (int r = 0; r < 16; ++r) { p0[r] *= C; p1[r] *= C; }
-    }
-    float mx = p0[0];
-#pragma unroll
-    for (int r = 1; r < 16; ++r) mx = fmaxf(mx, p0[r]);
-#pragma unroll
-    for (int r = 0; r < 16; ++r) mx = fmaxf(mx, p1[r]);
-    mx = fmaxf(mx, __shfl_xor(mx, 32));
+      mx = p0[0];
+#pragma unroll
+      for (int r = 1; r < 16; ++r) mx = fmaxf(mx, p0[r]);
+#pragma unroll
+      for (int r = 0; r < 16; ++r) mx = fmaxf(mx, p1[r]);
+      mx = fmaxf(mx, xor32(mx)) * C;
+    }
     const float mn = fmaxf(m, mx);
     const float alpha = __builtin_amdgcn_exp2f(m - mn);
     m = mn;
-    float ps = 0.f;
-#pragma unroll
-    for (int r = 0; r < 16; ++r) { p0[r] = __builtin_amdgcn_exp2f(p0[r] - mn); ps += p0[r]; }
-#pragma unroll
-    for (int r = 0; r < 16; ++r) { p1[r] = __builtin_amdgcn_exp2f(p1[r] - mn); ps += p1[r]; }
-    ps += __shfl_xor(ps, 32);
+    f2_t ps2 = {0.f, 0.f};
+    if (NA && j >= nt0) {
+#pragma unroll
+      for (int r = 0; r < 16; r += 2) {
+        p0[r] = __builtin_amdgcn_exp2f(p0[r] - mn); p0[r + 1] = __builtin_amdgcn_exp2f(p0[r + 1] - mn);
+        p1[r] = __builtin_amdgcn_exp2f(p1[r] - mn); p1[r + 1] = __builtin_amdgcn_exp2f(p1[r + 1] - mn);
+        f2_t a = {p0[r], p0[r + 1]}, b = {p1[r], p1[r + 1]};
+        ps2 += a; ps2 += b;
+      }
+    } else {
+      const f2_t c2 = {C, C}, nm2 = {-mn, -mn};
+#pragma unroll
+      for (int r = 0; r < 16; r += 2) {
+        f2_t a = {p0[r], p0[r + 1]}, b = {p1[r], p1[r + 1]};
+        a = a * c2 + nm2; b = b * c2 + nm2;
+        p0[r] = __builtin_amdgcn_exp2f(a[0]); p0[r + 1] = __builtin_amdgcn_exp2f(a[1]);
+        p1[r] = __builtin_amdgcn_exp2f(b[0]); p1[r + 1] = __builtin_amdgcn_exp2f(b[1]);
+        f2_t ea = {p0[r], p0[r + 1]}, eb = {p1[r], p1[r + 1]};
+        ps2 += ea; ps2 += eb;
+      }
+    }
+    float ps = ps2[0] + ps2[1];
+    ps += xor32(ps);
     l = l * alpha + ps;
     if (__any(alpha != 1.f)) {
 #pragma unroll
@@ -626,24 +665,51 @@
 #pragma unroll
         for (int r = 0; r < 16; ++r) o[d][r] *= alpha;
     }
+    u32x4 w0 = {cvtpk(p0[0], p0[1]), cvtpk(p0[2], p0[3]), cvtpk(p0[4], p0[5]), cvtpk(p0[6], p0[7])};
+    u32x4 w1 = {cvtpk(p0[8], p0[9]), cvtpk(p0[10], p0[11]), cvtpk(p0[12], p0[13]), cvtpk(p0[14], p0[15])};
+    u32x4 w2 = {cvtpk(p1[0], p1[1]), cvtpk(p1[2], p1[3]), cvtpk(p1[4], p1[5]), cvtpk(p1[6], p1[7])};
+    u32x4 w3 = {cvtpk(p1[8], p1[9]), cvtpk(p1[10], p1[11]), cvtpk(p1[12], p1[13]), cvtpk(p1[14], p1[15])};
+    pa[0] = __builtin_bit_cast(bf16x8, w0); pa[1] = __builtin_bit_cast(bf16x8, w1);
+    pa[2] = __builtin_bit_cast(bf16x8, w2); pa[3] = __builtin_bit_cast(bf16x8, w3);
+  };
+  auto pv = [&](const bf16x8* pa, const char* buf) {
+#pragma unroll
+    for (int d = 0; d < 4; ++d) {
+      s16x4 lo[4], hi[4];
+#pragma unroll
+      for (int s = 0; s < 4; ++s) {
+        lo[s] = __builtin_amdgcn_ds_read_tr16_b64_v4i16((s16x4 __attribute__((address_space(3)))*)(buf + vad[d] + (16 * s) * 256));
+        hi[s] = __builtin_amdgcn_ds_read_tr16_b64_v4i16((s16x4 __attribute__((address_space(3)))*)(buf + vad[d] + (16 * s + 8) * 256));
+      }
+#pragma unroll
+      for (int s = 0; s < 4; ++s) {
+        bf16x8 vb = {lo[s][0], lo[s][1], lo[s][2], lo[s][3], hi[s][0], hi[s][1], hi[s][2], hi[s][3]};
+        o[d] = mfma(vb, pa[s], o[d]);
+      }
+    }
+  };
+
+  if (!lag) {
+    int sl = 0;
+    for (int j = 0; j <= ntile; ++j) {
+      asm volatile("s_waitcnt vmcnt(0)" ::: "memory");
+      __builtin_amdgcn_s_barrier();
+      const int sn = sl == 2 ? 0 : sl + 1;
+      if (j + 1 < ntile) issue_tile(j + 1, sn);
+      if (j < ntile) { bf16x8 pa[4]; qk_sm(pa, lds + sl * ATT_BUF, j); pv(pa, lds + sl * ATT_BUF); }
+      sl = sn;
+    }
+  } else {
     bf16x8 pa[4];
-    {
-      u32x4 w0 = {cvtpk(p0[0], p0[1]), cvtpk(p0[2], p0[3]), cvtpk(p0[4], p0[5]), cvtpk(p0[6], p0[7])};
-      u32x4 w1 = {cvtpk(p0[8], p0[9]), cvtpk(p0[10], p0[11]), cvtpk(p0[12], p0[13]), cvtpk(p0[14], p0[15])};
-      u32x4 w2 = {cvtpk(p1[0], p1[1]), cvtpk(p1[2], p1[3]), cvtpk(p1[4], p1[5]), cvtpk(p1[6], p1[7])};
-      u32x4 w3 = {cvtpk(p1[8], p1[9]), cvtpk(p1[10], p1[11]), cvtpk(p1[12], p1[13]), cvtpk(p1[14], p1[15])};
-      pa[0] = __builtin_bit_cast(bf16x8, w0); pa[1] = __builtin_bit_cast(bf16x8, w1);
-      pa[2] = __builtin_bit_cast(bf16x8, w2); pa[3] = __builtin_bit_cast(bf16x8, w3);
-    }
-#pragma unroll
-    for (int d = 0; d < 4; ++d) {
-#pragma unroll
-      for (int s = 0; s < 4; ++s) {
-        s16x4 lo = __builtin_amdgcn_ds_read_tr16_b64_v4i16((s16x4 __attribute__((address_space(3)))*)(buf + vad[d] + (16 * s) * 256));
-        s16x4 hi = __builtin_amdgcn_ds_read_tr16_b64_v4i16((s16x4 __attribute__((address_space(3)))*)(buf + vad[d] + (16 * s + 8) * 256));
-        bf16x8 vb = {lo[0], lo[1], lo[2], lo[3], hi[0], hi[1], hi[2], hi[3]};
-        o[d] = mfma(vb, pa[s], o[d]);
-      }
+    int sl = 0;
+    for (int j = 0; j <= ntile; ++j) {
+      asm volatile("s_waitcnt vmcnt(0)" ::: "memory");
+      __builtin_amdgcn_s_barrier();
+      const int sn = sl == 2 ? 0 : sl + 1, sp = sl == 0 ? 2 : sl - 1;
+      if (j + 1 < ntile) issue_tile(j + 1, sn);
+      if (j > 0) pv(pa, lds + sp * ATT_BUF);
+      if (j < ntile) qk_sm(pa, lds + sl * ATT_BUF, j);
+      sl = sn;
     }
   }
   const float linv = 1.f / l;
@@ -672,12 +738,24 @@
   const bfu* P = (const bfu*)(p.ws + WS_PBUF);
   bfu* O = (bfu*)(p.ws + WS_HBUF);
   const float* tr = tr_stage(tid, o, lds);
-  for (int rr = 0; rr < 32; ++rr) {
-    size_t t = (size_t)(t0 + wid * 32 + rr);
-    f2_t v = *(const f2_t*)(tr + rr * ATT_TR_ROW + lane * 2);
-    unsigned g = *(const unsigned*)(P + t * EVEN_IN + gcol + lane * 2);
-    *(unsigned*)(O + t * D + ocol + lane * 2) = cvtpk(v[0] * silu(bflo(g)), v[1] * silu(bfhi(g)));
-  }
+#pragma unroll 1
+  for (int r0 = 0; r0 < 32; r0 += 8) {
+    unsigned g[8];
+#pragma unroll
+    for (int u = 0; u < 8; ++u) g[u] = *(const unsigned*)(P + (size_t)(t0 + wid * 32 + r0 + u) * EVEN_IN + gcol + lane * 2);
+#pragma unroll
+    for (int u = 0; u < 8; ++u) {
+      f2_t v = *(const f2_t*)(tr + (r0 + u) * ATT_TR_ROW + lane * 2);
+      *(unsigned*)(O + (size_t)(t0 + wid * 32 + r0 + u) * D + ocol + lane * 2) = cvtpk(v[0] * silu(bflo(g[u])), v[1] * silu(bfhi(g[u])));
+    }
+  }
+}
+
+DI int xcd_item(int item) {
+  if (gridDim.x != 256) return item;
+  const int blk = item & 255, sweep = item >> 8;
+  const int xcd = blk & 7, slot = blk >> 3, gl = slot >> 3, qb = slot & 7;
+  return sweep * 256 + ((gl * 8 + xcd) << 3) + qb;
 }
 
 DI void phase_attn_even(const Params& p, int li, char* lds) {
@@ -693,7 +771,8 @@
   for (; item < 512; item += gridDim.x) {
     const int tid = opaque(threadIdx.x), lane = tid & 63, wid = tid >> 6, r32 = lane & 31, hh = lane >> 5;
     f32x16 o[4];
-    int b = item >> 6, hd = (item >> 3) & 7, qb = item & 7;
+    const int xi = xcd_item(item);
+    int b = xi >> 6, hd = (xi >> 3) & 7, qb = xi & 7;
     int t0 = TP + b * 2048 + qb * 256;
     int trow = t0 + wid * 32 + r32;
     int s = qb * 256 + wid * 32 + r32;
@@ -704,7 +783,7 @@
   }
   for (; item < 1024; item += gridDim.x) {
     const int tid = opaque(threadIdx.x), lane = tid & 63, wid = tid >> 6, r32 = lane & 31, hh = lane >> 5;
-    const int it = item - 512;
+    const int it = xcd_item(item - 512);
     f32x16 o[4];
     int b = it >> 6, hd = (it >> 3) & 7, qb = it & 7;
     int t0 = TP + b * 2048 + qb * 256;
@@ -770,7 +849,8 @@
     const int tid = opaque(threadIdx.x), lane = tid & 63, wid = tid >> 6, r32 = lane & 31, hh = lane >> 5;
     int b, hd, t0; Seg s0, s1;
     if (item < 512) {
-      b = item >> 6; hd = (item >> 3) & 7; int qb = item & 7;
+      const int xi = xcd_item(item);
+      b = xi >> 6; hd = (xi >> 3) & 7; int qb = xi & 7;
       t0 = TP + b * 2048 + qb * 256;
       const bfu* Pl = P + (size_t)(TP + b * 2048) * ODD_IN;
       s0 = Seg{cdk + (size_t)((b * 2 + li) * 512) * 2048 + hd * 256, cdv + (size_t)((b * 2 + li) * 512) * 2048 + hd * 256, 2048, 2048, 512};
@@ -790,7 +870,8 @@
       f32x16 o[4];
       Seg a0 = s0, a1 = s1;
       a0.K += c * 128; a1.K += c * 128; a0.V += vh * 128; a1.V += vh * 128;
-      attn_core<128, false, false>(tid, o, P + (size_t)trow * ODD_IN + hd * 256 + c * 128 + hh * 8, a0, a1, CD, lds, 0, 0, 0, 0.f, 0.f);
+      for (int rep = 0; rep < p.nrep; ++rep)
+        attn_core<128, false, false>(tid, o, P + (size_t)trow * ODD_IN + hd * 256 + c * 128 + hh * 8, a0, a1, CD, lds, 0, 0, 0, 0.f, 0.f);
       float* sc = scr + vh * 32768 + tid;
       if (c == 1) {
         float ss = 0.f;
@@ -820,11 +901,16 @@
       const float* tr = tr_stage(tid, o, lds);
       const int colb = hd * 256 + half * 128 + lane * 2;
       const float g0 = gsub[half * 128 + lane * 2], g1 = gsub[half * 128 + lane * 2 + 1];
-      for (int rr = 0; rr < 32; ++rr) {
-        size_t t = (size_t)(t0 + wid * 32 + rr);
-        f2_t v = *(const f2_t*)(tr + rr * ATT_TR_ROW + lane * 2);
-        unsigned g = *(const unsigned*)(P + t * ODD_IN + 6144 + colb);
-        *(unsigned*)(O + t * D + colb) = cvtpk(v[0] * g0 * silu(bflo(g)), v[1] * g1 * silu(bfhi(g)));
+#pragma unroll 1
+      for (int r0 = 0; r0 < 32; r0 += 8) {
+        unsigned g[8];
+#pragma unroll
+        for (int u = 0; u < 8; ++u) g[u] = *(const unsigned*)(P + (size_t)(t0 + wid * 32 + r0 + u) * ODD_IN + 6144 + colb);
+#pragma unroll
+        for (int u = 0; u < 8; ++u) {
+          f2_t v = *(const f2_t*)(tr + (r0 + u) * ATT_TR_ROW + lane * 2);
+          *(unsigned*)(O + (size_t)(t0 + wid * 32 + r0 + u) * D + colb) = cvtpk(v[0] * g0 * silu(bflo(g[u])), v[1] * g1 * silu(bfhi(g[u])));
+        }
       }
     }
   }
@@ -879,15 +965,82 @@
   }
 }
 
+
+#define XB_TMO      128
+#define XB_XCNT(j)  (256  + 64 * (j))
+#define XB_XSUB(j)  (1280 + 64 * (j))
+#define XB_XGEN(j)  (2304 + 64 * (j))
+#define XB_TOP      3328
+#define XB_TOPGEN   3392
+#define XCD_BAR_WORDS 3456
+#define XB_SPIN_CAP (1u << 22)
+#define LAS __attribute__((address_space(3)))
+DI unsigned xb_ld(unsigned* p)              { return __hip_atomic_load(p, __ATOMIC_RELAXED, __HIP_MEMORY_SCOPE_AGENT); }
+DI unsigned xb_add(unsigned* p, unsigned v) { return __hip_atomic_fetch_add(p, v, __ATOMIC_RELAXED, __HIP_MEMORY_SCOPE_AGENT); }
+DI unsigned xb_xcc_id() { return (unsigned)__builtin_amdgcn_s_getreg((3 << 11) | 20) & 0xFu; }
+#define XB_SPIN(cond, bar) do { unsigned _sp = 0; while (cond) { __builtin_amdgcn_s_sleep(1); \
+    if ((++_sp & 255u) == 0u) { if (xb_ld(&(bar)[XB_TMO])) break; if (_sp > XB_SPIN_CAP) { atomicAdd(&(bar)[XB_TMO], 1u); break; } } } } while (0)
+struct XcdBarrier { unsigned* bar; unsigned x; volatile LAS unsigned* st; };
+DI XcdBarrier xcd_barrier_post(unsigned* bar, volatile LAS unsigned* st) {
+  XcdBarrier b; b.bar = bar; b.x = xb_xcc_id(); b.st = st;
+  if (threadIdx.x == 0) (void)xb_add(&bar[XB_XCNT(b.x)], 1u);
+  return b;
+}
+DI void xcd_barrier_complete(unsigned* bar, unsigned x, unsigned& nloc, unsigned& nx) {
+  const unsigned G = gridDim.x * gridDim.y * gridDim.z;
+  unsigned sum, cnt, mine, sp = 0u;
+  for (;;) {
+    sum = 0u; cnt = 0u; mine = 0u;
+#pragma unroll
+    for (unsigned j = 0; j < 16; ++j) { const unsigned c = xb_ld(&bar[XB_XCNT(j)]); sum += c; cnt += (c > 0u) ? 1u : 0u; mine = (j == x) ? c : mine; }
+    if (sum == G) break;
+    __builtin_amdgcn_s_sleep(1);
+    if ((++sp & 255u) == 0u) { if (xb_ld(&bar[XB_TMO])) break; if (sp > XB_SPIN_CAP) { atomicAdd(&bar[XB_TMO], 1u); break; } }
+  }
+  nloc = mine > 0u ? mine : 1u; nx = cnt > 0u ? cnt : 1u;
+}
+DI void xcd_barrier(const XcdBarrier& b) {
+  asm volatile("s_waitcnt vmcnt(0)" ::: "memory");
+  __syncthreads();
+  if (threadIdx.x == 0) {
+    unsigned* bar = b.bar;
+    __builtin_amdgcn_s_waitcnt(0);
+    unsigned nloc = b.st[0], nx = b.st[1];
+    if (nloc == 0u) { xcd_barrier_complete(bar, b.x, nloc, nx); b.st[0] = nloc; b.st[1] = nx; }
+    const unsigned old = xb_add(&bar[XB_XSUB(b.x)], 1u);
+    const unsigned gen = old / nloc;
+    if (old + 1u == (gen + 1u) * nloc) {
+      __builtin_amdgcn_fence(__ATOMIC_RELEASE, "agent");
+      asm volatile("s_waitcnt vmcnt(0)" ::: "memory");
+      const unsigned og = xb_add(&bar[XB_TOP], 1u);
+      const unsigned tg = og / nx;
+      if (og + 1u == (tg + 1u) * nx) xb_add(&bar[XB_TOPGEN], 1u);
+      else XB_SPIN(xb_ld(&bar[XB_TOPGEN]) == tg, bar);
+      __builtin_amdgcn_fence(__ATOMIC_ACQUIRE, "agent");
+      xb_add(&bar[XB_XGEN(b.x)], 1u);
+      asm volatile("s_waitcnt vmcnt(0)" ::: "memory");
+    } else {
+      XB_SPIN(xb_ld(&bar[XB_XGEN(b.x)]) == gen, bar);
+      __builtin_amdgcn_fence(__ATOMIC_ACQUIRE, "agent");
+      asm volatile("s_waitcnt vmcnt(0)" ::: "memory");
+    }
+  }
+  __syncthreads();
+}
+
 constexpr int N_PHASES = 22;
 constexpr int LDS_BYTES = 8 * 32 * ATT_TR_ROW * 4;
 
 __global__ void __launch_bounds__(512, 2) fwd_megakernel(Params p) {
   __shared__ __attribute__((aligned(16))) char lds[LDS_BYTES];
+  __shared__ uint4 xb_words;
   cg::grid_group grid = cg::this_grid();
+  if (threadIdx.x == 0) xb_words = make_uint4(0u, 0u, 0u, 0u);
+  __syncthreads();
+  XcdBarrier xb = xcd_barrier_post((unsigned*)(p.ws + WS_BAR), (volatile LAS unsigned*)&xb_words);
   for (int ph = p.lo; ph < p.hi; ++ph) {
     run_phase(p, ph, lds);
-    if (ph + 1 < p.hi) grid.sync();
+    if (ph + 1 < p.hi) { if (ph == 0) grid.sync(); else xcd_barrier(xb); }
   }
 }
 
@@ -912,8 +1065,23 @@
   for (int i = 0; i < 25; ++i) p.in[i] = (const float*)d_in[i];
   p.out = (float*)d_out;
   p.ws = (char*)d_ws;
+#ifndef NREP
+#define NREP 1
+#endif
+  p.nrep = NREP; p.pad = 0;
+#ifndef PROBE_PHASE
   p.lo = 0; p.hi = N_PHASES;
   void* args[] = {&p};
+  (void)hipMemsetAsync((char*)d_ws + WS_BAR, 0, 16384, stream);
   hipError_t e = hipLaunchCooperativeKernel((void*)fwd_megakernel, dim3(grid_blocks), dim3(512), args, 0, stream);
   if (e != hipSuccess) fprintf(stderr, "cooperative launch failed: %s (grid %d)\n", hipGetErrorString(e), grid_blocks);
-}
+#else
+  void* args[] = {&p};
+  p.lo = 0; p.hi = PROBE_PHASE + 1;
+  (void)hipMemsetAsync((char*)d_ws + WS_BAR, 0, 16384, stream);
+  (void)hipLaunchCooperativeKernel((void*)fwd_megakernel, dim3(grid_blocks), dim3(512), args, 0, stream);
+  p.lo = PROBE_PHASE; p.hi = N_PHASES;
+  (void)hipMemsetAsync((char*)d_ws + WS_BAR, 0, 16384, stream);
+  (void)hipLaunchCooperativeKernel((void*)fwd_megakernel, dim3(grid_blocks), dim3(512), args, 0, stream);
+#endif
+}
```

New measurement: 8.415 ms. 4.5% less time.
